# Optimization experiments

Hardware: AMD Instinct MI355X
Metric: run time of the kernel (lower is better)

## Reference

```python
"""One inference step (DEPTH layers) of a hybrid decoder with parallel head groups.

Each layer:
  h = RMSNorm(x)
  [q | f | i | g | u] = h @ w_in                         (one combined input projection)
  head group A (HGRN2, 4 heads, key dim 128, value dim 128):
      f_t = lb + (1-lb)*sigmoid(f), S_t = diag(f_t) S_{t-1} + (1-f_t) outer i_t,
      o_t = S_t^T silu(q_t); per-head RMSNorm; output gate sigmoid(g)
  head group B (multi-scale causal pooling, 4 channel groups, windows 2/4/8/16):
      trailing mean over the window (cumulative-sum form) minus the token,
      per-group linear map, per-channel scale
  x = x + concat(A, B) @ w_out                            (one output projection)
  x = x + CrossAttn(RMSNorm(x), memory K/V)               (4 heads over 256 memory tokens)
  x = x + SwiGLU(RMSNorm(x))
final RMSNorm.

Inputs:
  x_prompt    (BATCH, SEQ, D_MODEL)          positions 0..SEQ-1
  x_sample    (DEC_BATCH, DEC_SEQ, D_MODEL)  positions PAST_LEN..PAST_LEN+DEC_SEQ-1
  mem_prompt  (BATCH, 256, D_MODEL)
  state_hgrn  (DEPTH, DEC_BATCH, 4, 128, 128)   HGRN2 recurrent matrix state
  state_pool  (DEPTH, DEC_BATCH, 15, 512)       last 15 pooling-input rows
  cache_mem_k (DEPTH, DEC_BATCH, 256, 4, 256)   memory keys
  cache_mem_v (DEPTH, DEC_BATCH, 256, 4, 256)   memory values
  weights (leading DEPTH axis; hgrn_lb is a shared (DEPTH+1, 512) table)

Returns the tuple
  (y_prompt        (BATCH, SEQ, D_MODEL),
   y_sample        (DEC_BATCH, DEC_SEQ, D_MODEL),
   new_hgrn_prompt (DEPTH, BATCH, 4, 128, 128),
   new_pool_prompt (DEPTH, BATCH, 15, 512),
   new_mem_k_prompt(DEPTH, BATCH, 256, 4, 256),
   new_mem_v_prompt(DEPTH, BATCH, 256, 4, 256),
   new_hgrn_sample (DEPTH, DEC_BATCH, 4, 128, 128),
   new_pool_sample (DEPTH, DEC_BATCH, 15, 512))
"""
import jax, jax.numpy as jnp
from jax import lax

D_MODEL = 1024
BATCH = 8
SEQ = 2048
DEPTH = 1
DEC_BATCH = 128
DEC_SEQ = 1
PAST_LEN = 16384

MIX_WIDTH = D_MODEL
HGRN_WIDTH = MIX_WIDTH // 2
HGRN_HEADS = 4
HGRN_DK = HGRN_WIDTH // HGRN_HEADS
HGRN_DV = HGRN_WIDTH // HGRN_HEADS
HGRN_CHUNK = 64
POOL_WIDTH = MIX_WIDTH - HGRN_WIDTH
POOL_WINDOWS = (2, 4, 8, 16)
POOL_GROUPS = len(POOL_WINDOWS)
POOL_GROUP_DIM = POOL_WIDTH // POOL_GROUPS
POOL_STATE = max(POOL_WINDOWS) - 1
IN_PROJ = 4 * HGRN_WIDTH + POOL_WIDTH
MEM_LEN = 256
X_HEADS = 4
X_HEAD_DIM = D_MODEL // X_HEADS
D_FF = -(-8 * D_MODEL // (3 * 256)) * 256
EPS = 1e-6


def rmsnorm(x, g):
    xf = x.astype(jnp.float32)
    y = xf * lax.rsqrt(jnp.mean(xf * xf, axis=-1, keepdims=True) + EPS)
    return (y * g.astype(jnp.float32)).astype(x.dtype)


def hgrn2_chunked(q, k, v, logf, s0):
    """q, k, logf: (B, L, H, DK); v: (B, L, H, DV); s0: (B, H, DK, DV) float32.
    Per-token inclusive recurrence evaluated block-wise over chunks of C positions."""
    B, L, H, DK = q.shape
    DV = v.shape[-1]
    C = HGRN_CHUNK if L % HGRN_CHUNK == 0 else L
    n = L // C

    def chunks(a):
        return a.reshape(B, n, C, H, a.shape[-1]).transpose(1, 0, 3, 2, 4)

    causal = jnp.tril(jnp.ones((C, C), dtype=bool))
    mid = (C - 1) // 2

    def step(S, inp):
        qc, kc, vc, lc = inp
        b = jnp.cumsum(lc, axis=2)
        m = b[:, :, mid:mid + 1, :]
        inter = jnp.einsum('bhck,bhkv->bhcv', qc * jnp.exp(b), S)
        a = jnp.einsum('bhck,bhsk->bhcs', qc * jnp.exp(b - m), kc * jnp.exp(m - b))
        intra = jnp.einsum('bhcs,bhsv->bhcv', jnp.where(causal, a, 0.0), vc)
        b_end = b[:, :, -1:, :]
        S = jnp.exp(b_end[:, :, 0, :])[..., None] * S + jnp.einsum(
            'bhck,bhcv->bhkv', kc * jnp.exp(b_end - b), vc)
        return S, inter + intra

    S, o = lax.scan(step, s0, (chunks(q), chunks(k), chunks(v), chunks(logf)))
    return o.transpose(1, 0, 3, 2, 4).reshape(B, L, H, DV), S


def multiscale_pool(u, past, start_pos):
    """u: (B, L, POOL_WIDTH) new rows; past: (B, POOL_STATE, POOL_WIDTH) preceding rows
    (zeros before position 0). Trailing-window mean per channel group minus the token."""
    B, L, _ = u.shape
    P = POOL_STATE
    ext = jnp.concatenate([past.astype(jnp.float32), u.astype(jnp.float32)], axis=1)
    cs = jnp.concatenate([jnp.zeros((B, 1, POOL_WIDTH), jnp.float32),
                          jnp.cumsum(ext, axis=1)], axis=1)
    pos = start_pos + jnp.arange(L)
    outs = []
    for g, w in enumerate(POOL_WINDOWS):
        sl = slice(g * POOL_GROUP_DIM, (g + 1) * POOL_GROUP_DIM)
        hi = cs[:, P + 1:P + 1 + L, sl]
        lo = cs[:, P + 1 - w:P + 1 - w + L, sl]
        cnt = jnp.minimum(pos + 1, w).astype(jnp.float32)[None, :, None]
        outs.append((hi - lo) / cnt)
    return jnp.concatenate(outs, axis=-1) - u.astype(jnp.float32)


def mem_kv(mem, g, w_kv):
    B, M, _ = mem.shape
    kv = rmsnorm(mem, g) @ w_kv
    k, v = jnp.split(kv, 2, axis=-1)
    return (k.reshape(B, M, X_HEADS, X_HEAD_DIM), v.reshape(B, M, X_HEADS, X_HEAD_DIM))


def cross_attend(h, mk, mv, w_q, w_o):
    B, L, _ = h.shape
    q = (h @ w_q).reshape(B, L, X_HEADS, X_HEAD_DIM)
    s = jnp.einsum('blhd,bmhd->bhlm', q.astype(jnp.float32), mk.astype(jnp.float32)) * (X_HEAD_DIM ** -0.5)
    p = jax.nn.softmax(s, axis=-1)
    o = jnp.einsum('bhlm,bmhd->blhd', p, mv.astype(jnp.float32))
    return o.reshape(B, L, D_MODEL).astype(h.dtype) @ w_o


def run_trunk(x, s_hgrn, s_pool, mem_k, mem_v, start_pos, lb_all, g_mix, w_in, hgrn_norm,
              pool_mix, pool_scale, w_out, g_cross, w_cq, w_co, g_ffn, w_ffn_in, w_ffn_out, g_final):
    B, L, _ = x.shape
    new_h, new_p = [], []
    for l in range(DEPTH):
        h = rmsnorm(x, g_mix[l])
        proj = h @ w_in[l]
        qr, fr, ir, gr, u = jnp.split(
            proj, [HGRN_WIDTH, 2 * HGRN_WIDTH, 3 * HGRN_WIDTH, 4 * HGRN_WIDTH], axis=-1)
        lb = lb_all[l]
        zf = fr.astype(jnp.float32)
        logf = jnp.log(lb + (1.0 - lb) * jax.nn.sigmoid(zf))
        kk = (1.0 - lb) * jax.nn.sigmoid(-zf)
        qq = jax.nn.silu(qr.astype(jnp.float32))
        shp = (B, L, HGRN_HEADS, HGRN_DK)
        o, S = hgrn2_chunked(qq.reshape(shp), kk.reshape(shp),
                             ir.astype(jnp.float32).reshape(B, L, HGRN_HEADS, HGRN_DV),
                             logf.reshape(shp), s_hgrn[l].astype(jnp.float32))
        o = o * lax.rsqrt(jnp.mean(o * o, axis=-1, keepdims=True) + EPS)
        o = o * hgrn_norm[l].astype(jnp.float32).reshape(HGRN_HEADS, HGRN_DV)
        y_a = o.reshape(B, L, HGRN_WIDTH) * jax.nn.sigmoid(gr.astype(jnp.float32))
        new_h.append(S.astype(x.dtype))
        past = s_pool[l].astype(u.dtype)
        pooled = multiscale_pool(u, past, start_pos)
        y_b = jnp.einsum('blgc,gcd->blgd',
                         pooled.reshape(B, L, POOL_GROUPS, POOL_GROUP_DIM),
                         pool_mix[l].astype(jnp.float32)).reshape(B, L, POOL_WIDTH)
        y_b = y_b * pool_scale[l].astype(jnp.float32)
        new_p.append(jnp.concatenate([past, u], axis=1)[:, -POOL_STATE:].astype(x.dtype))
        x = x + jnp.concatenate([y_a, y_b], axis=-1).astype(x.dtype) @ w_out[l]
        x = x + cross_attend(rmsnorm(x, g_cross[l]), mem_k[l], mem_v[l], w_cq[l], w_co[l])
        a, bgate = jnp.split(rmsnorm(x, g_ffn[l]) @ w_ffn_in[l], 2, axis=-1)
        x = x + (jax.nn.silu(a) * bgate) @ w_ffn_out[l]
    return rmsnorm(x, g_final), jnp.stack(new_h), jnp.stack(new_p)


def setup_inputs(seed: int = 0) -> dict:
    key = jax.random.key(seed)
    ks = jax.random.split(key, 24)
    f32 = jnp.float32
    nrm = lambda k, s, sc: jax.random.normal(k, s, f32) * sc
    gain = lambda k, s: 1.0 + 0.02 * jax.random.normal(k, s, f32)
    return {
        "x_prompt": nrm(ks[0], (BATCH, SEQ, D_MODEL), 1.0),
        "x_sample": nrm(ks[1], (DEC_BATCH, DEC_SEQ, D_MODEL), 1.0),
        "mem_prompt": nrm(ks[2], (BATCH, MEM_LEN, D_MODEL), 1.0),
        "state_hgrn": nrm(ks[3], (DEPTH, DEC_BATCH, HGRN_HEADS, HGRN_DK, HGRN_DV), 0.3),
        "state_pool": nrm(ks[4], (DEPTH, DEC_BATCH, POOL_STATE, POOL_WIDTH), 1.0),
        "cache_mem_k": nrm(ks[5], (DEPTH, DEC_BATCH, MEM_LEN, X_HEADS, X_HEAD_DIM), 1.0),
        "cache_mem_v": nrm(ks[6], (DEPTH, DEC_BATCH, MEM_LEN, X_HEADS, X_HEAD_DIM), 1.0),
        "g_mix": gain(ks[7], (DEPTH, D_MODEL)),
        "w_in": nrm(ks[8], (DEPTH, D_MODEL, IN_PROJ), D_MODEL ** -0.5),
        "hgrn_lb": nrm(ks[9], (DEPTH + 1, HGRN_WIDTH), 0.1),
        "hgrn_norm": gain(ks[10], (DEPTH, HGRN_WIDTH)),
        "pool_mix": nrm(ks[11], (DEPTH, POOL_GROUPS, POOL_GROUP_DIM, POOL_GROUP_DIM), POOL_GROUP_DIM ** -0.5),
        "pool_scale": gain(ks[12], (DEPTH, POOL_WIDTH)),
        "w_out": nrm(ks[13], (DEPTH, MIX_WIDTH, D_MODEL), MIX_WIDTH ** -0.5),
        "g_mem": gain(ks[14], (DEPTH, D_MODEL)),
        "w_mem_kv": nrm(ks[15], (DEPTH, D_MODEL, 2 * D_MODEL), D_MODEL ** -0.5),
        "g_cross": gain(ks[16], (DEPTH, D_MODEL)),
        "w_cq": nrm(ks[17], (DEPTH, D_MODEL, D_MODEL), D_MODEL ** -0.5),
        "w_co": nrm(ks[18], (DEPTH, D_MODEL, D_MODEL), D_MODEL ** -0.5),
        "g_ffn": gain(ks[19], (DEPTH, D_MODEL)),
        "w_ffn_in": nrm(ks[20], (DEPTH, D_MODEL, 2 * D_FF), D_MODEL ** -0.5),
        "w_ffn_out": nrm(ks[21], (DEPTH, D_FF, D_MODEL), D_FF ** -0.5),
        "g_final": gain(ks[22], (D_MODEL,)),
    }


def reference(x_prompt, x_sample, mem_prompt, state_hgrn, state_pool, cache_mem_k, cache_mem_v,
              g_mix, w_in, hgrn_lb, hgrn_norm, pool_mix, pool_scale, w_out, g_mem, w_mem_kv,
              g_cross, w_cq, w_co, g_ffn, w_ffn_in, w_ffn_out, g_final):
    lb_all = jnp.cumsum(jax.nn.softmax(hgrn_lb.astype(jnp.float32), axis=0), axis=0)
    kv = [mem_kv(mem_prompt, g_mem[l], w_mem_kv[l]) for l in range(DEPTH)]
    new_mem_k = jnp.stack([p[0] for p in kv])
    new_mem_v = jnp.stack([p[1] for p in kv])
    s0_hgrn = jnp.zeros((DEPTH, BATCH, HGRN_HEADS, HGRN_DK, HGRN_DV), x_prompt.dtype)
    s0_pool = jnp.zeros((DEPTH, BATCH, POOL_STATE, POOL_WIDTH), x_prompt.dtype)
    y_prompt, hgrn_p, pool_p = run_trunk(
        x_prompt, s0_hgrn, s0_pool, new_mem_k, new_mem_v, 0, lb_all, g_mix, w_in, hgrn_norm,
        pool_mix, pool_scale, w_out, g_cross, w_cq, w_co, g_ffn, w_ffn_in, w_ffn_out, g_final)
    y_sample, hgrn_s, pool_s = run_trunk(
        x_sample, state_hgrn, state_pool, cache_mem_k, cache_mem_v, PAST_LEN, lb_all, g_mix, w_in,
        hgrn_norm, pool_mix, pool_scale, w_out, g_cross, w_cq, w_co, g_ffn, w_ffn_in, w_ffn_out, g_final)
    return (y_prompt, y_sample, hgrn_p, pool_p, new_mem_k, new_mem_v, hgrn_s, pool_s)
```

## Files before the change

kernel.hip:

```cpp
#include <hip/hip_runtime.h>
#include <hip/hip_cooperative_groups.h>
#include <cstdio>
#include <cstdint>
namespace cg = cooperative_groups;
namespace pg8 {
#define PG8_LAS __attribute__((address_space(3)))
typedef unsigned short bf16_t;
typedef short bf16x8 __attribute__((ext_vector_type(8)));
typedef float f32x4 __attribute__((ext_vector_type(4)));
typedef unsigned u32x4 __attribute__((ext_vector_type(4)));
constexpr int BM = 256, BK = 64, HALF = 128, HTB = HALF * BK * 2  , STAGE_BYTES = 8 * HTB, NXCD = 8, WGM = 8;

__host__ __device__ __forceinline__ int lds_byte(int r, int c) { const int st = (r >> 4) * 2 + (c >> 5), rr = r & 15, cc = c & 31, ob = rr * 64 + cc * 2; return st * 1024 + (ob ^ (((ob >> 9) & 1) << 5)); }
__host__ __device__ __forceinline__ void stage_rc(int b, int& R, int& C) { const int st = b / 1024, sb = b % 1024, swz = sb ^ (((sb >> 9) & 1) << 5); R = (st >> 1) * 16 + swz / 64; C = (st & 1) * 32 + (swz % 64) / 2; }
__host__ __device__ __forceinline__ int perm32(int rho) { const int n = rho >> 4, i = rho & 15; return 8 * (i >> 2) + 4 * n + (i & 3); }

struct Unit { int pm, pn; };
struct Gemm { const bf16_t* A; const bf16_t* Bt; int M, N, K; };

struct StaticOrder {
    int nM, nN, nwg, G, c;
    __host__ __device__ void init(int M, int N, int G_, int c_) { nM = M / BM; nN = N / BM; nwg = nM * nN; G = G_; c = c_; }
    __host__ __device__ bool next(int i, Unit& u) const {
        const long L = (long)i * G + c; if (L >= nwg) return false;
        int wgid = (int)L; { const int q = nwg / NXCD, r = nwg % NXCD, xcd = wgid % NXCD, off = wgid / NXCD; wgid = (xcd < r ? xcd * (q + 1) : r * (q + 1) + (xcd - r) * q) + off; }
        const int nig = WGM * nN, gid = wgid / nig, fm = gid * WGM, gsz = (nM - fm) < WGM ? (nM - fm) : WGM;
        u.pm = fm + ((wgid % nig) % gsz); u.pn = (wgid % nig) / gsz; return true;
    }
    __device__ __forceinline__ void a_ready(const Unit&) const {}
    __device__ __forceinline__ void done(const Unit&) const {}
};

__device__ __forceinline__ unsigned cvt_pk_bf16(float lo, float hi) { unsigned r; asm volatile("v_cvt_pk_bf16_f32 %0, %1, %2" : "=v"(r) : "v"(lo), "v"(hi)); return r; }
typedef unsigned u32x2 __attribute__((ext_vector_type(2)));
__device__ __forceinline__ float sigm(float z) { return 1.0f / (1.0f + __expf(-z)); }
constexpr float RMS_EPS = 1e-6f;

struct EpiInProj {
    static constexpr bool PERM = true, AFTER_DRAIN = false;
    bf16_t *QQ, *KK, *VV, *GG; float *LF, *UU; const float* lbraw;
    __device__ __forceinline__ void operator()(const f32x4 (&acc)[2][2][4][2], const Unit& u, int wr, int wc, int fr, int fq) const {
        const int seg = u.pn >> 1, colt = (u.pn & 1) * 256;
        const int row0 = u.pm * BM + wr * 64 + fr;
#pragma unroll
        for (int bj = 0; bj < 2; ++bj) {
            const int cs = colt + bj * HALF + wc * 32 + 8 * fq;
            float lb[8];
            if (seg == 1) {
#pragma unroll
                for (int j = 0; j < 8; ++j) { const float l0 = lbraw[cs + j], l1 = lbraw[512 + cs + j]; lb[j] = 1.0f / (1.0f + __expf(l1 - l0)); }
            } else {
#pragma unroll
                for (int j = 0; j < 8; ++j) lb[j] = 0.f;
            }
#pragma unroll
            for (int ai = 0; ai < 2; ++ai)
#pragma unroll
                for (int m = 0; m < 4; ++m) {
                    const size_t off = (size_t)(row0 + ai * HALF + m * 16) * 512 + cs;
                    const f32x4 v0 = acc[ai][bj][m][0], v1 = acc[ai][bj][m][1];
                    float z[8] = {v0[0], v0[1], v0[2], v0[3], v1[0], v1[1], v1[2], v1[3]};
                    if (seg == 0) {
#pragma unroll
                        for (int j = 0; j < 8; ++j) z[j] = z[j] * sigm(z[j]);
                        u32x4 w; w.x = cvt_pk_bf16(z[0], z[1]); w.y = cvt_pk_bf16(z[2], z[3]); w.z = cvt_pk_bf16(z[4], z[5]); w.w = cvt_pk_bf16(z[6], z[7]);
                        *(u32x4*)(QQ + off) = w;
                    } else if (seg == 1) {
                        float lf[8], kk[8];
#pragma unroll
                        for (int j = 0; j < 8; ++j) { const float e = __expf(-z[j]); const float sg = 1.0f / (1.0f + e); const float sgn = e / (1.0f + e);
                            lf[j] = __logf(lb[j] + (1.0f - lb[j]) * sg); kk[j] = (1.0f - lb[j]) * sgn; }
                        *(f32x4*)(LF + off) = (f32x4){lf[0], lf[1], lf[2], lf[3]}; *(f32x4*)(LF + off + 4) = (f32x4){lf[4], lf[5], lf[6], lf[7]};
                        u32x4 w; w.x = cvt_pk_bf16(kk[0], kk[1]); w.y = cvt_pk_bf16(kk[2], kk[3]); w.z = cvt_pk_bf16(kk[4], kk[5]); w.w = cvt_pk_bf16(kk[6], kk[7]);
                        *(u32x4*)(KK + off) = w;
                    } else if (seg == 2) {
                        u32x4 w; w.x = cvt_pk_bf16(z[0], z[1]); w.y = cvt_pk_bf16(z[2], z[3]); w.z = cvt_pk_bf16(z[4], z[5]); w.w = cvt_pk_bf16(z[6], z[7]);
                        *(u32x4*)(VV + off) = w;
                    } else if (seg == 3) {
#pragma unroll
                        for (int j = 0; j < 8; ++j) z[j] = sigm(z[j]);
                        u32x4 w; w.x = cvt_pk_bf16(z[0], z[1]); w.y = cvt_pk_bf16(z[2], z[3]); w.z = cvt_pk_bf16(z[4], z[5]); w.w = cvt_pk_bf16(z[6], z[7]);
                        *(u32x4*)(GG + off) = w;
                    } else {
                        *(f32x4*)(UU + off) = v0; *(f32x4*)(UU + off + 4) = v1;
                    }
                }
        }
    }
};

struct EpiMemKV {
    static constexpr bool PERM = true, AFTER_DRAIN = false;
    float *outK, *outV; bf16_t* KB;
    __device__ __forceinline__ void operator()(const f32x4 (&acc)[2][2][4][2], const Unit& u, int wr, int wc, int fr, int fq) const {
        const bool isk = u.pn < 4; float* o = isk ? outK : outV; const int colt = (u.pn & 3) * 256;
        const int row0 = u.pm * BM + wr * 64 + fr;
#pragma unroll
        for (int ai = 0; ai < 2; ++ai)
#pragma unroll
            for (int m = 0; m < 4; ++m)
#pragma unroll
                for (int bj = 0; bj < 2; ++bj) {
                    const size_t off = (size_t)(row0 + ai * HALF + m * 16) * 1024 + colt + bj * HALF + wc * 32 + 8 * fq;
                    const f32x4 v0 = acc[ai][bj][m][0], v1 = acc[ai][bj][m][1];
                    *(f32x4*)(o + off) = v0; *(f32x4*)(o + off + 4) = v1;
                    if (isk) { u32x4 w; w.x = cvt_pk_bf16(v0[0], v0[1]); w.y = cvt_pk_bf16(v0[2], v0[3]); w.z = cvt_pk_bf16(v1[0], v1[1]); w.w = cvt_pk_bf16(v1[2], v1[3]); *(u32x4*)(KB + off) = w; }
                }
    }
};

struct EpiBf16Scale {
    static constexpr bool PERM = true, AFTER_DRAIN = false;
    bf16_t* O; int ldc; const float* ss; float scale;
    __device__ __forceinline__ void operator()(const f32x4 (&acc)[2][2][4][2], const Unit& u, int wr, int wc, int fr, int fq) const {
        const int row0 = u.pm * BM + wr * 64 + fr;
        float ssv[2][4];
#pragma unroll
        for (int ai = 0; ai < 2; ++ai)
#pragma unroll
            for (int m = 0; m < 4; ++m) ssv[ai][m] = ss ? ss[row0 + ai * HALF + m * 16] : 0.f;
#pragma unroll
        for (int ai = 0; ai < 2; ++ai)
#pragma unroll
            for (int m = 0; m < 4; ++m) {
                const int row = row0 + ai * HALF + m * 16;
                const float sc = ss ? scale * __builtin_amdgcn_rsqf(ssv[ai][m] * (1.0f / 1024.0f) + RMS_EPS) : scale;
#pragma unroll
                for (int bj = 0; bj < 2; ++bj) {
                    const size_t off = (size_t)row * ldc + u.pn * BM + bj * HALF + wc * 32 + 8 * fq;
                    const f32x4 v0 = acc[ai][bj][m][0] * sc, v1 = acc[ai][bj][m][1] * sc;
                    u32x4 w; w.x = cvt_pk_bf16(v0[0], v0[1]); w.y = cvt_pk_bf16(v0[2], v0[3]); w.z = cvt_pk_bf16(v1[0], v1[1]); w.w = cvt_pk_bf16(v1[2], v1[3]);
                    *(u32x4*)(O + off) = w;
                }
            }
    }
};

struct EpiResid {
    static constexpr bool PERM = true, AFTER_DRAIN = false;
    const float* baseP; const float* baseS; int base_rows;
    float* out; int out_rows;
    bf16_t* outb; float* ss;
    __device__ __forceinline__ void operator()(const f32x4 (&acc)[2][2][4][2], const Unit& u, int wr, int wc, int fr, int fq) const {
        const int row0 = u.pm * BM + wr * 64 + fr;
#pragma unroll
        for (int ai = 0; ai < 2; ++ai) {
            f32x4 pre[4][2][2];
#pragma unroll
            for (int m = 0; m < 4; ++m) { const int row = row0 + ai * HALF + m * 16;
                const float* bp = row < 16384 ? baseP + (size_t)row * 1024 : baseS + (size_t)(row - 16384) * 1024; const bool bok = row < base_rows;
#pragma unroll
                for (int bj = 0; bj < 2; ++bj) { const int col = u.pn * BM + bj * HALF + wc * 32 + 8 * fq;
                    pre[m][bj][0] = (f32x4){0.f, 0.f, 0.f, 0.f}; pre[m][bj][1] = pre[m][bj][0];
                    if (bok) { pre[m][bj][0] = *(const f32x4*)(bp + col); pre[m][bj][1] = *(const f32x4*)(bp + col + 4); } } }
#pragma unroll
            for (int m = 0; m < 4; ++m) {
                const int row = row0 + ai * HALF + m * 16; const bool ook = row < out_rows;
                float s = 0.f;
#pragma unroll
                for (int bj = 0; bj < 2; ++bj) {
                    const int col = u.pn * BM + bj * HALF + wc * 32 + 8 * fq;
                    const f32x4 v0 = acc[ai][bj][m][0] + pre[m][bj][0], v1 = acc[ai][bj][m][1] + pre[m][bj][1];
                    s += (v0[0] * v0[0] + v0[1] * v0[1]) + (v0[2] * v0[2] + v0[3] * v0[3]) + (v1[0] * v1[0] + v1[1] * v1[1]) + (v1[2] * v1[2] + v1[3] * v1[3]);
                    if (ook) { *(f32x4*)(out + (size_t)row * 1024 + col) = v0; *(f32x4*)(out + (size_t)row * 1024 + col + 4) = v1; }
                    if (outb) { u32x4 w; w.x = cvt_pk_bf16(v0[0], v0[1]); w.y = cvt_pk_bf16(v0[2], v0[3]); w.z = cvt_pk_bf16(v1[0], v1[1]); w.w = cvt_pk_bf16(v1[2], v1[3]); *(u32x4*)(outb + (size_t)row * 1024 + col) = w; }
                }
                s += __shfl_xor(s, 16); s += __shfl_xor(s, 32);
                if (fq == 0) atomicAdd(ss + row, s);
            }
        }
    }
};

struct EpiSwiGLU {
    static constexpr bool PERM = true, AFTER_DRAIN = false;
    bf16_t* ACT; const float* ss;
    __device__ __forceinline__ void operator()(const f32x4 (&acc)[2][2][4][2], const Unit& u, int wr, int wc, int fr, int fq) const {
        const int row0 = u.pm * BM + wr * 64 + fr;
        float ssv[2][4];
#pragma unroll
        for (int ai = 0; ai < 2; ++ai)
#pragma unroll
            for (int m = 0; m < 4; ++m) ssv[ai][m] = ss[row0 + ai * HALF + m * 16];
#pragma unroll
        for (int ai = 0; ai < 2; ++ai)
#pragma unroll
            for (int m = 0; m < 4; ++m) {
                const int row = row0 + ai * HALF + m * 16;
                const float r = __builtin_amdgcn_rsqf(ssv[ai][m] * (1.0f / 1024.0f) + RMS_EPS);
#pragma unroll
                for (int bj = 0; bj < 2; ++bj) {
                    const int J = u.pn * 128 + bj * 64 + wc * 16 + 4 * fq;
                    const f32x4 a = acc[ai][bj][m][0] * r, b = acc[ai][bj][m][1] * r;
                    float o[4];
#pragma unroll
                    for (int j = 0; j < 4; ++j) o[j] = a[j] * sigm(a[j]) * b[j];
                    u32x2 w; w.x = cvt_pk_bf16(o[0], o[1]); w.y = cvt_pk_bf16(o[2], o[3]);
                    *(u32x2*)(ACT + (size_t)row * 2816 + J) = w;
                }
            }
    }
};

template <class Epi, class Sched, bool ALIGN_EPI = false, bool SP2 = false>
__device__ __forceinline__ void gemm_phase(PG8_LAS unsigned char* lds, const Gemm g, const Sched& S, const Epi& E) {
    const int tid = threadIdx.x, wid = __builtin_amdgcn_readfirstlane(tid >> 6), lane = tid & 63, wr = wid >> 2, wc = wid & 3, fr = lane & 15, fq = lane >> 4;
    const int K = g.K, nt = K / BK;
    unsigned voffA[2], voffB[2];
#pragma unroll
    for (int i = 0; i < 2; ++i) { int R, C; stage_rc(tid * 16 + i * 8192, R, C); const int Rb = Epi::PERM ? ((R & ~31) + perm32(R & 31)) : R;
        voffA[i] = (unsigned)(R * K + C) * 2u; voffB[i] = (unsigned)(Rb * K + C) * 2u; }
    const size_t kstep = (size_t)(BK * 2);
    const size_t hstep = (size_t)HALF * K * 2;
    const size_t tstep = 2 * hstep;
    const unsigned ldsw = (unsigned)wid * 1024u;
    const int aoff = lds_byte(wr * 64 + fr, fq * 8), boff = lds_byte(wc * 32 + fr, fq * 8);
#define PG8_SA(b, h) (((b) * 2 + (h)) * HTB)
#define PG8_SB(b, h) ((4 + (b) * 2 + (h)) * HTB)
#define PG8_STAGE(bufoff, gbase, voff) do { _Pragma("unroll") for (int _i = 0; _i < 2; ++_i) \
        __builtin_amdgcn_global_load_lds((const unsigned*)((const char*)(gbase) + (voff)[_i]), (PG8_LAS unsigned*)(lds + (bufoff) + ldsw + _i * 8192), 16, 0, 0); } while (0)
#define PG8_LDA(dst, b, h) do { _Pragma("unroll") for (int m = 0; m < 4; ++m) _Pragma("unroll") for (int k = 0; k < 2; ++k) dst[m][k] = *(const PG8_LAS bf16x8*)(lds + PG8_SA(b, h) + aoff + m * 2048 + k * 1024); } while (0)
#define PG8_LDB(dst, b, h) do { _Pragma("unroll") for (int n = 0; n < 2; ++n) _Pragma("unroll") for (int k = 0; k < 2; ++k) dst[n][k] = *(const PG8_LAS bf16x8*)(lds + PG8_SB(b, h) + boff + n * 2048 + k * 1024); } while (0)
#define PG8_MMA(ai, bj, At, Bt) do { __builtin_amdgcn_s_setprio(1); _Pragma("unroll") for (int m = 0; m < 4; ++m) _Pragma("unroll") for (int n = 0; n < 2; ++n) _Pragma("unroll") for (int k = 0; k < 2; ++k) \
        acc[ai][bj][m][n] = __builtin_amdgcn_mfma_f32_16x16x32_bf16(Bt[n][k], At[m][k], acc[ai][bj][m][n], 0, 0, 0); __builtin_amdgcn_s_setprio(0); } while (0)
#define PG8_WAIT_V(n) asm volatile("s_waitcnt vmcnt(" #n ")" ::: "memory")
#define PG8_WAIT_L(n) asm volatile("s_waitcnt lgkmcnt(" #n ")" ::: "memory")
#define PG8_BAR __builtin_amdgcn_s_barrier()
#define PG8_SCHED __builtin_amdgcn_sched_barrier(0)
    Unit cur, nxt; int ui = 0;
    if (!S.next(0, cur)) return;
    f32x4 acc[2][2][4][2];
#pragma unroll
    for (int a = 0; a < 2; ++a)
#pragma unroll
        for (int b = 0; b < 2; ++b)
#pragma unroll
            for (int m = 0; m < 4; ++m)
#pragma unroll
                for (int n = 0; n < 2; ++n) acc[a][b][m][n] = (f32x4){0.f, 0.f, 0.f, 0.f};
    bf16x8 At[4][2], B0[2][2], B1[2][2];
    const char* cA = (const char*)g.A + (size_t)cur.pm * tstep; const char* cB = (const char*)g.Bt + (size_t)cur.pn * tstep;
    S.a_ready(cur);
    if constexpr (SP2) {
        PG8_STAGE(PG8_SB(0, 0), cB, voffB); PG8_STAGE(PG8_SB(0, 1), cB + hstep, voffB); PG8_STAGE(PG8_SA(0, 0), cA, voffA); PG8_STAGE(PG8_SA(0, 1), cA + hstep, voffA);
        if (wr == 1) PG8_BAR;
        PG8_WAIT_V(2); PG8_BAR;
        PG8_STAGE(PG8_SB(1, 0), cB + kstep, voffB); PG8_STAGE(PG8_SA(1, 0), cA + kstep, voffA); PG8_STAGE(PG8_SB(1, 1), cB + hstep + kstep, voffB);
        PG8_WAIT_V(6); PG8_BAR;
    } else {
        PG8_STAGE(PG8_SB(0, 0), cB, voffB); PG8_STAGE(PG8_SA(0, 0), cA, voffA); PG8_STAGE(PG8_SB(0, 1), cB + hstep, voffB); PG8_STAGE(PG8_SA(0, 1), cA + hstep, voffA);
        if (wr == 1) PG8_BAR;
        PG8_WAIT_V(4); PG8_BAR;
        PG8_STAGE(PG8_SB(1, 0), cB + kstep, voffB); PG8_STAGE(PG8_SA(1, 0), cA + kstep, voffA); PG8_STAGE(PG8_SB(1, 1), cB + hstep + kstep, voffB);
        PG8_WAIT_V(6); PG8_BAR;
    }
    for (;;) {
        const bool has_next = S.next(ui + 1, nxt);
        const char* nA = has_next ? (const char*)g.A + (size_t)nxt.pm * tstep : cA; const char* nB = has_next ? (const char*)g.Bt + (size_t)nxt.pn * tstep : cB;
        for (int t = 0; t < nt; t += 2) {
            const bool last = (t == nt - 2);
            const char* a1 = cA + (size_t)(t + 1) * kstep;
            const char* a2 = last ? nA : cA + (size_t)(t + 2) * kstep; const char* b2 = last ? nB : cB + (size_t)(t + 2) * kstep;
            const char* a3 = a2 + kstep; const char* b3 = b2 + kstep;
            if (last && has_next) S.a_ready(nxt);
            if constexpr (SP2) {
            PG8_LDB(B0, 0, 0); PG8_LDB(B1, 0, 1); PG8_SCHED; PG8_LDA(At, 0, 0); PG8_STAGE(PG8_SA(1, 1), a1 + hstep, voffA);
            PG8_WAIT_V(8); PG8_WAIT_L(0); PG8_BAR; PG8_MMA(0, 0, At, B0); PG8_MMA(0, 1, At, B1); PG8_BAR; PG8_SCHED;
            PG8_LDA(At, 0, 1); PG8_STAGE(PG8_SB(0, 0), b2, voffB); PG8_STAGE(PG8_SB(0, 1), b2 + hstep, voffB); PG8_STAGE(PG8_SA(0, 0), a2, voffA);
            PG8_WAIT_V(8); PG8_WAIT_L(0); PG8_BAR; PG8_MMA(1, 0, At, B0); PG8_MMA(1, 1, At, B1); PG8_BAR; PG8_SCHED;
            PG8_LDB(B0, 1, 0); PG8_LDB(B1, 1, 1); PG8_SCHED; PG8_LDA(At, 1, 0); PG8_STAGE(PG8_SA(0, 1), a2 + hstep, voffA);
            PG8_WAIT_V(8); PG8_WAIT_L(0); PG8_BAR; PG8_MMA(0, 0, At, B0); PG8_MMA(0, 1, At, B1); PG8_BAR; PG8_SCHED;
            PG8_LDA(At, 1, 1); PG8_STAGE(PG8_SB(1, 0), b3, voffB); PG8_STAGE(PG8_SB(1, 1), b3 + hstep, voffB); PG8_STAGE(PG8_SA(1, 0), a3, voffA);
            PG8_WAIT_V(8); PG8_WAIT_L(0); PG8_BAR; PG8_MMA(1, 0, At, B0); PG8_MMA(1, 1, At, B1); PG8_BAR; PG8_SCHED;
            } else {
            PG8_LDB(B0, 0, 0); PG8_SCHED; PG8_LDA(At, 0, 0); PG8_STAGE(PG8_SA(1, 1), a1 + hstep, voffA);
            PG8_WAIT_L(8); PG8_BAR; PG8_WAIT_L(0); PG8_MMA(0, 0, At, B0); PG8_BAR; PG8_SCHED;
            PG8_LDB(B1, 0, 1); PG8_STAGE(PG8_SB(0, 0), b2, voffB);
            PG8_BAR; PG8_WAIT_L(0); PG8_MMA(0, 1, At, B1); PG8_BAR;
            PG8_LDA(At, 0, 1); PG8_STAGE(PG8_SA(0, 0), a2, voffA);
            PG8_BAR; PG8_WAIT_L(0); PG8_MMA(1, 0, At, B0); PG8_BAR; PG8_SCHED;
            PG8_STAGE(PG8_SB(0, 1), b2 + hstep, voffB);
            PG8_WAIT_V(6); PG8_BAR; PG8_MMA(1, 1, At, B1); PG8_BAR;
            PG8_LDB(B0, 1, 0); PG8_SCHED; PG8_LDA(At, 1, 0); PG8_STAGE(PG8_SA(0, 1), a2 + hstep, voffA);
            PG8_WAIT_L(8); PG8_BAR; PG8_WAIT_L(0); PG8_MMA(0, 0, At, B0); PG8_BAR; PG8_SCHED;
            PG8_LDB(B1, 1, 1); PG8_STAGE(PG8_SB(1, 0), b3, voffB);
            PG8_BAR; PG8_WAIT_L(0); PG8_MMA(0, 1, At, B1); PG8_BAR;
            PG8_LDA(At, 1, 1); PG8_STAGE(PG8_SA(1, 0), a3, voffA);
            PG8_BAR; PG8_WAIT_L(0); PG8_MMA(1, 0, At, B0); PG8_BAR; PG8_SCHED;
            PG8_STAGE(PG8_SB(1, 1), b3 + hstep, voffB);
            PG8_WAIT_V(6); PG8_BAR; PG8_MMA(1, 1, At, B1); PG8_BAR;
            }
        }
        if constexpr (ALIGN_EPI) { if (wr == 0) PG8_BAR; }
        if constexpr (!Epi::AFTER_DRAIN) { E(acc, cur, wr, wc, fr, fq); S.done(cur); }
        if (!has_next) break;
#pragma unroll
        for (int a = 0; a < 2; ++a)
#pragma unroll
            for (int b = 0; b < 2; ++b)
#pragma unroll
                for (int m = 0; m < 4; ++m)
#pragma unroll
                    for (int n = 0; n < 2; ++n) acc[a][b][m][n] = (f32x4){0.f, 0.f, 0.f, 0.f};
        cur = nxt; cA = nA; cB = nB; ++ui;
        if constexpr (ALIGN_EPI) { if (wr == 1) PG8_BAR; }
    }
    PG8_WAIT_V(0);
    if constexpr (!ALIGN_EPI) { if (wr == 0) PG8_BAR; }
    PG8_BAR;
    if constexpr (Epi::AFTER_DRAIN) { E.fused(acc, cur, wr, wc, fr, fq, lds, wid, lane); S.done(cur); }
#undef PG8_SA
#undef PG8_SB
#undef PG8_STAGE
#undef PG8_LDA
#undef PG8_LDB
#undef PG8_MMA
#undef PG8_WAIT_V
#undef PG8_WAIT_L
#undef PG8_BAR
#undef PG8_SCHED
}
}
#define LAS __attribute__((address_space(3)))
#define XB_TMO      128
#define XB_XCNT(j)  (256  + 64 * (j))
#define XB_XSUB(j)  (1280 + 64 * (j))
#define XB_XGEN(j)  (2304 + 64 * (j))
#define XB_TOP      3328
#define XB_TOPGEN   3392
#define XCD_BAR_WORDS 3456
#define XB_SPIN_CAP (1u << 18)

__device__ __forceinline__ unsigned xb_ld(unsigned* p)              { return __hip_atomic_load(p, __ATOMIC_RELAXED, __HIP_MEMORY_SCOPE_AGENT); }
__device__ __forceinline__ unsigned xb_add(unsigned* p, unsigned v) { return __hip_atomic_fetch_add(p, v, __ATOMIC_RELAXED, __HIP_MEMORY_SCOPE_AGENT); }
__device__ __forceinline__ unsigned xb_xcc_id() { return (unsigned)__builtin_amdgcn_s_getreg((3 << 11) | 20) & 0xFu; }
#define XB_SPIN(cond, bar) do { unsigned _sp = 0; while (cond) { __builtin_amdgcn_s_sleep(1); \
    if ((++_sp & 255u) == 0u) { if (xb_ld(&(bar)[XB_TMO])) break; if (_sp > XB_SPIN_CAP) { atomicAdd(&(bar)[XB_TMO], 1u); break; } } } } while (0)

struct XcdBarrier {
    unsigned* bar; unsigned x;
    volatile LAS unsigned* st;
};

__device__ __forceinline__ XcdBarrier xcd_barrier_post(unsigned* bar, volatile LAS unsigned* st) {
    XcdBarrier b; b.bar = bar; b.x = xb_xcc_id(); b.st = st;
    if (threadIdx.x == 0) (void)xb_add(&bar[XB_XCNT(b.x)], 1u);
    return b;
}
__device__ __forceinline__ void xcd_barrier_complete(unsigned* bar, unsigned x, unsigned& nloc, unsigned& nx) {
    const unsigned G = gridDim.x * gridDim.y * gridDim.z;
    unsigned sum, cnt, mine, sp = 0u;
    for (;;) {
        sum = 0u; cnt = 0u; mine = 0u;
#pragma unroll
        for (unsigned j = 0; j < 16; ++j) { const unsigned c = xb_ld(&bar[XB_XCNT(j)]); sum += c; cnt += (c > 0u) ? 1u : 0u; mine = (j == x) ? c : mine; }
        if (sum == G) break;
        __builtin_amdgcn_s_sleep(1);
        if ((++sp & 255u) == 0u) { if (xb_ld(&bar[XB_TMO])) break; if (sp > XB_SPIN_CAP) { atomicAdd(&bar[XB_TMO], 1u); break; } }
    }
    nloc = mine > 0u ? mine : 1u; nx = cnt > 0u ? cnt : 1u;
}

__device__ __forceinline__ void xcd_barrier(const XcdBarrier& b) {
    asm volatile("s_waitcnt vmcnt(0)" ::: "memory");
    __syncthreads();
    if (threadIdx.x == 0) {
        unsigned* bar = b.bar;
        __builtin_amdgcn_s_waitcnt(0);
        unsigned nloc = b.st[0], nx = b.st[1];
        if (nloc == 0u) { xcd_barrier_complete(bar, b.x, nloc, nx); b.st[0] = nloc; b.st[1] = nx; }
        const unsigned old = xb_add(&bar[XB_XSUB(b.x)], 1u);
        const unsigned gen = old / nloc;
        if (old + 1u == (gen + 1u) * nloc) {
            __builtin_amdgcn_fence(__ATOMIC_RELEASE, "agent");
            asm volatile("s_waitcnt vmcnt(0)" ::: "memory");
            const unsigned og = xb_add(&bar[XB_TOP], 1u);
            const unsigned tg = og / nx;
            if (og + 1u == (tg + 1u) * nx) xb_add(&bar[XB_TOPGEN], 1u);
            else XB_SPIN(xb_ld(&bar[XB_TOPGEN]) == tg, bar);
            __builtin_amdgcn_fence(__ATOMIC_ACQUIRE, "agent");
            xb_add(&bar[XB_XGEN(b.x)], 1u);
            asm volatile("s_waitcnt vmcnt(0)" ::: "memory");
        } else {
            XB_SPIN(xb_ld(&bar[XB_XGEN(b.x)]) == gen, bar);
            __builtin_amdgcn_fence(__ATOMIC_ACQUIRE, "agent");
            asm volatile("s_waitcnt vmcnt(0)" ::: "memory");
        }
    }
    __syncthreads();
}

using pg8::bf16_t; using pg8::f32x4; using pg8::u32x4; using pg8::bf16x8;
typedef unsigned u32x2v __attribute__((ext_vector_type(2)));
constexpr int DM = 1024, NPR = 16384, NSM = 128, MT = 16640, NVALID = 16512, SEQ = 2048;
constexpr int HW = 512, NIN = 2560, DFF = 2816, NFF2 = 5632, MEMR = 2048;
constexpr float EPS = 1e-6f;
constexpr int NTHREADS = 512;
constexpr int LDS_BYTES = 147456;

constexpr size_t O_YP = 0, O_YS = 16777216, O_HP = 16908288, O_PP = 17432576, O_MK = 17494016, O_MV = 19591168, O_HS = 21688320, O_PS = 30076928;

constexpr size_t MiB = 1u << 20;
constexpr size_t WS_SS1 = 0, WS_SS2 = 128 * 1024, WS_SS3 = 256 * 1024, WS_BAR = 512 * 1024, BAR_BYTES = 16384;
constexpr size_t WS_WIN = 1 * MiB, WS_WOUT = 6 * MiB, WS_WCQ = 8 * MiB, WS_WCO = 10 * MiB, WS_WFFI = 12 * MiB, WS_WFFO = 23 * MiB, WS_WKV = 29 * MiB, WS_PMIX = 33 * MiB;
constexpr size_t WS_MEMH = 34 * MiB, WS_KB = 38 * MiB, WS_VT = 42 * MiB, WS_DEC = 46 * MiB;
constexpr size_t WS_H0 = 47 * MiB;
constexpr size_t WS_MIX = 80 * MiB;
constexpr size_t WS_X1 = 113 * MiB;
constexpr size_t WS_Q = 178 * MiB;
constexpr size_t WS_O = 211 * MiB;
constexpr size_t WS_SL = 244 * MiB;
constexpr size_t WS_A = 309 * MiB;
constexpr size_t WS_QQ = WS_A, WS_KK = WS_A + 17 * MiB, WS_VV = WS_A + 34 * MiB, WS_GG = WS_A + 51 * MiB, WS_LF = WS_A + 68 * MiB, WS_UU = WS_A + 101 * MiB;
constexpr size_t WS_END = 443 * MiB;

struct Args { const float* in[23]; float* out; unsigned char* ws; int ph_lo, ph_hi; };

__device__ __forceinline__ unsigned f2bf(float f) { unsigned u = __builtin_bit_cast(unsigned, f); return (u + 0x7fffu + ((u >> 16) & 1u)) >> 16; }
__device__ __forceinline__ unsigned pk2(float lo, float hi) { return f2bf(lo) | (f2bf(hi) << 16); }
__device__ __forceinline__ float bf2f(unsigned h) { return __uint_as_float(h << 16); }
__device__ __forceinline__ float bfe(const u32x4& v, int j) { const unsigned w = v[j >> 1]; return (j & 1) ? __uint_as_float(w & 0xffff0000u) : __uint_as_float(w << 16); }
__device__ __forceinline__ unsigned short bfr(const u32x4& v, int j) { const unsigned w = v[j >> 1]; return (unsigned short)((j & 1) ? (w >> 16) : (w & 0xffffu)); }
__device__ __forceinline__ float wave_sum(float v) {
#pragma unroll
    for (int o = 1; o < 64; o <<= 1) v += __shfl_xor(v, o);
    return v;
}
#define MFMA16(a, b, c) __builtin_amdgcn_mfma_f32_16x16x32_bf16((a), (b), (c), 0, 0, 0)

template <int MODE>
__device__ __forceinline__ void tr_item(const float* W, int K, int N, bf16_t* WT, const float* gk, float* scr, int item, int lane) {
    const int nblk = N / 32, kb = item / nblk, nb = item % nblk, k0 = 64 * kb, n0 = 32 * nb;
    float wv[32];
#pragma unroll
    for (int i = 0; i < 32; ++i) { const int kk = 2 * i + (lane >> 5); wv[i] = W[(size_t)(k0 + kk) * N + n0 + (lane & 31)]; }
#pragma unroll
    for (int i = 0; i < 32; ++i) { const int kk = 2 * i + (lane >> 5); scr[kk * 33 + (lane & 31)] = wv[i]; }
    asm volatile("s_waitcnt lgkmcnt(0)" ::: "memory");
    const int c = lane & 7;
    float g8[8];
#pragma unroll
    for (int i = 0; i < 8; ++i) g8[i] = gk ? gk[k0 + 8 * c + i] : 1.0f;
#pragma unroll
    for (int j = 0; j < 4; ++j) { const int n = (lane >> 3) + 8 * j; const float* s = scr + (8 * c) * 33 + n;
        u32x4 o; o.x = pk2(s[0 * 33] * g8[0], s[1 * 33] * g8[1]); o.y = pk2(s[2 * 33] * g8[2], s[3 * 33] * g8[3]); o.z = pk2(s[4 * 33] * g8[4], s[5 * 33] * g8[5]); o.w = pk2(s[6 * 33] * g8[6], s[7 * 33] * g8[7]);
        int row = n0 + n;
        if (MODE == 1) { const int half = row >= DFF ? 1 : 0; const int J = row - half * DFF;
            row = 256 * (J >> 7) + 128 * ((J >> 6) & 1) + 32 * ((J >> 4) & 3) + 8 * ((J >> 2) & 3) + 4 * half + (J & 3); }
        *(u32x4*)(WT + (size_t)row * K + k0 + 8 * c) = o; }
    asm volatile("s_waitcnt lgkmcnt(0)" ::: "memory");
}
__device__ __forceinline__ void rms_row_to_bf16(const float* xrow, const float* g, bf16_t* orow, int lane) {
    const f32x4* xr = (const f32x4*)xrow + lane; const f32x4* gr = (const f32x4*)g + lane;
    f32x4 v[4]; float s = 0.f;
#pragma unroll
    for (int j = 0; j < 4; ++j) { v[j] = xr[64 * j]; s += (v[j].x * v[j].x + v[j].y * v[j].y) + (v[j].z * v[j].z + v[j].w * v[j].w); }
    const float rstd = 1.0f / sqrtf(wave_sum(s) * (1.f / DM) + EPS);
    unsigned long long* o8 = (unsigned long long*)orow + lane;
#pragma unroll
    for (int j = 0; j < 4; ++j) { const f32x4 gg = gr[64 * j];
        o8[64 * j] = (unsigned long long)pk2(v[j].x * rstd * gg.x, v[j].y * rstd * gg.y) | ((unsigned long long)pk2(v[j].z * rstd * gg.z, v[j].w * rstd * gg.w) << 32); }
}
__device__ __forceinline__ void rms_row2_to_bf16(const float* xrow, const float* g, bf16_t* orow, int lane) {
    const f32x4* xr = (const f32x4*)xrow + lane; const f32x4* gr = (const f32x4*)g + lane;
    f32x4 v[2][4]; float s[2] = {0.f, 0.f};
#pragma unroll
    for (int r = 0; r < 2; ++r)
#pragma unroll
        for (int j = 0; j < 4; ++j) v[r][j] = xr[r * 256 + 64 * j];
#pragma unroll
    for (int r = 0; r < 2; ++r)
#pragma unroll
        for (int j = 0; j < 4; ++j) s[r] += (v[r][j].x * v[r][j].x + v[r][j].y * v[r][j].y) + (v[r][j].z * v[r][j].z + v[r][j].w * v[r][j].w);
#pragma unroll
    for (int r = 0; r < 2; ++r) { const float rstd = 1.0f / sqrtf(wave_sum(s[r]) * (1.f / DM) + EPS); unsigned long long* o8 = (unsigned long long*)(orow + (size_t)r * DM) + lane;
#pragma unroll
        for (int j = 0; j < 4; ++j) { const f32x4 gg = gr[64 * j];
            o8[64 * j] = (unsigned long long)pk2(v[r][j].x * rstd * gg.x, v[r][j].y * rstd * gg.y) | ((unsigned long long)pk2(v[r][j].z * rstd * gg.z, v[r][j].w * rstd * gg.w) << 32); } }
}
__device__ __forceinline__ void p0_prologue(const Args& A, unsigned char* lds, int G) {
    const int tid = threadIdx.x, lane = tid & 63, wave = tid >> 6;
    float* scr = (float*)(lds + wave * 16384);
    unsigned char* ws = A.ws;
    const int gw = blockIdx.x * 8 + wave, NGW = G * 8;
    constexpr int I_IN = 16 * 80, I_OUT = 16 * 32, I_CQ = 16 * 32, I_CO = 16 * 32, I_FFI = 16 * 176, I_FFO = 44 * 32, I_KV = 16 * 64, I_PM = 4 * 8;
    constexpr int NITEMS = I_IN + I_OUT + I_CQ + I_CO + I_FFI + I_FFO + I_KV + I_PM;
    for (int it = gw; it < NITEMS; it += NGW) {
        int r = it;
        if (r < I_IN) { tr_item<0>(A.in[8], DM, NIN, (bf16_t*)(ws + WS_WIN), nullptr, scr, r, lane); continue; } r -= I_IN;
        if (r < I_OUT) { tr_item<0>(A.in[13], DM, DM, (bf16_t*)(ws + WS_WOUT), nullptr, scr, r, lane); continue; } r -= I_OUT;
        if (r < I_CQ) { tr_item<0>(A.in[17], DM, DM, (bf16_t*)(ws + WS_WCQ), A.in[16], scr, r, lane); continue; } r -= I_CQ;
        if (r < I_CO) { tr_item<0>(A.in[18], DM, DM, (bf16_t*)(ws + WS_WCO), nullptr, scr, r, lane); continue; } r -= I_CO;
        if (r < I_FFI) { tr_item<1>(A.in[20], DM, NFF2, (bf16_t*)(ws + WS_WFFI), A.in[19], scr, r, lane); continue; } r -= I_FFI;
        if (r < I_FFO) { tr_item<0>(A.in[21], DFF, DM, (bf16_t*)(ws + WS_WFFO), nullptr, scr, r, lane); continue; } r -= I_FFO;
        if (r < I_KV) { tr_item<0>(A.in[15], DM, 2 * DM, (bf16_t*)(ws + WS_WKV), nullptr, scr, r, lane); continue; } r -= I_KV;
        { const int g = r >> 3; tr_item<0>(A.in[11] + (size_t)g * 128 * 128, 128, 128, (bf16_t*)(ws + WS_PMIX) + (size_t)g * 128 * 128, nullptr, scr, r & 7, lane); }
    }
    bf16_t* H0 = (bf16_t*)(ws + WS_H0);
    for (int m = gw * 2; m < NVALID; m += NGW * 2) { const float* xr = m < NPR ? A.in[0] + (size_t)m * DM : A.in[1] + (size_t)(m - NPR) * DM; rms_row2_to_bf16(xr, A.in[7], H0 + (size_t)m * DM, lane); }
    bf16_t* MEMH = (bf16_t*)(ws + WS_MEMH);
    for (int m = gw; m < MEMR; m += NGW) rms_row_to_bf16(A.in[2] + (size_t)m * DM, A.in[14], MEMH + (size_t)m * DM, lane);
    const int gt = blockIdx.x * NTHREADS + tid, NGT = G * NTHREADS;
    for (int i = gt; i < (MT - NVALID) * DM / 8; i += NGT) { const u32x4 z = {0u, 0u, 0u, 0u};
        ((u32x4*)(ws + WS_H0) + (size_t)NVALID * DM / 8)[i] = z; ((u32x4*)(ws + WS_MIX) + (size_t)NVALID * DM / 8)[i] = z; ((u32x4*)(ws + WS_O) + (size_t)NVALID * DM / 8)[i] = z; }
    for (int i = gt; i < MT; i += NGT) { ((float*)(ws + WS_SS1))[i] = 0.f; ((float*)(ws + WS_SS2))[i] = 0.f; ((float*)(ws + WS_SS3))[i] = 0.f; }
}

constexpr int BS = 129;
constexpr int L_BC = 0, L_TOT = 33024, L_QM = 35072, L_KM = 52480, L_VT = 69888, L_SP = 88320, L_AL = 123136, L_PART = 132352, L_EM = 132864;
constexpr size_t WS_SPT = WS_X1;
__device__ __forceinline__ void hgrn_lf_load(f32x4 (&lf)[4], const float* LF, int R0, int C0, int t) {
#pragma unroll
    for (int i = 0; i < 4; ++i) { const int idx = i * 512 + t, s = idx >> 5, k4 = idx & 31; lf[i] = *(const f32x4*)(LF + (size_t)(R0 + s) * HW + C0 + k4 * 4); }
}
__device__ __forceinline__ void hgrn_cumsum(const f32x4 (&lf)[4], float* Bc, float* tot, int t) {
#pragma unroll
    for (int i = 0; i < 4; ++i) { const int idx = i * 512 + t, s = idx >> 5, k4 = idx & 31; const f32x4 v = lf[i];
        float* d = Bc + s * BS + k4 * 4; d[0] = v[0]; d[1] = v[1]; d[2] = v[2]; d[3] = v[3]; }
    __syncthreads();
    const int seg = t >> 7, k = t & 127; float run = 0.f;
#pragma unroll
    for (int i = 0; i < 16; ++i) { run += Bc[(seg * 16 + i) * BS + k]; Bc[(seg * 16 + i) * BS + k] = run; }
    tot[seg * 128 + k] = run;
    __syncthreads();
    float off = 0.f;
#pragma unroll
    for (int j = 0; j < 3; ++j) off += (j < seg) ? tot[j * 128 + k] : 0.f;
#pragma unroll
    for (int i = 0; i < 16; ++i) Bc[(seg * 16 + i) * BS + k] += off;
    __syncthreads();
}
__device__ __forceinline__ void hgrn_local_unit(const Args& A, unsigned char* lds, int unit) {
    const int t = threadIdx.x, w = t >> 6, l = t & 63, lr = l & 15, lq = l >> 4;
    const int bh = unit >> 5, c = unit & 31, b = bh >> 2, h = bh & 3, R0 = b * SEQ + c * 64, C0 = h * 128;
    unsigned char* ws = A.ws;
    float* Bc = (float*)(lds + L_BC); float* tot = (float*)(lds + L_TOT);
    bf16_t* kdT = (bf16_t*)(lds + L_QM); bf16_t* vT = (bf16_t*)(lds + L_VT);
    const bf16_t* KK = (const bf16_t*)(ws + WS_KK); const bf16_t* VV = (const bf16_t*)(ws + WS_VV);
    f32x4 lf[4]; u32x4 kkr[2], vvr[2];
    hgrn_lf_load(lf, (const float*)(ws + WS_LF), R0, C0, t);
#pragma unroll
    for (int i = 0; i < 2; ++i) { const int k0 = (w + 8 * i) * 8; kkr[i] = *(const u32x4*)(KK + (size_t)(R0 + l) * HW + C0 + k0); vvr[i] = *(const u32x4*)(VV + (size_t)(R0 + l) * HW + C0 + k0); }
    hgrn_cumsum(lf, Bc, tot, t);
#pragma unroll
    for (int i = 0; i < 2; ++i) { const int s = l, k0 = (w + 8 * i) * 8;
        const u32x4 kk = kkr[i], vv = vvr[i];
#pragma unroll
        for (int j = 0; j < 8; ++j) { const float e = __expf(Bc[63 * BS + k0 + j] - Bc[s * BS + k0 + j]);
            kdT[(k0 + j) * 72 + s] = (bf16_t)f2bf(bfe(kk, j) * e); vT[(k0 + j) * 72 + s] = bfr(vv, j); } }
    __syncthreads();
    f32x4 acc[8];
#pragma unroll
    for (int i = 0; i < 8; ++i) acc[i] = (f32x4){0.f, 0.f, 0.f, 0.f};
#pragma unroll
    for (int ks = 0; ks < 2; ++ks) { const bf16x8 a = *(const bf16x8*)(kdT + (16 * w + lr) * 72 + ks * 32 + lq * 8);
#pragma unroll
        for (int vt = 0; vt < 8; ++vt) { const bf16x8 bb = *(const bf16x8*)(vT + (16 * vt + lr) * 72 + ks * 32 + lq * 8); acc[vt] = MFMA16(a, bb, acc[vt]); } }
    float* SLT = (float*)(ws + WS_SL) + (size_t)unit * 16384;
#pragma unroll
    for (int vt = 0; vt < 8; ++vt) *(f32x4*)(SLT + (16 * vt + lr) * 128 + 16 * w + lq * 4) = acc[vt];
    if (t < 128) ((float*)(ws + WS_DEC))[unit * 128 + t] = __expf(Bc[63 * BS + t]);
    __syncthreads();
}
__device__ __forceinline__ void hgrn_out_unit(const Args& A, unsigned char* lds, int unit) {
    const int t = threadIdx.x, w = t >> 6, l = t & 63, lr = l & 15, lq = l >> 4;
    const int bh = unit >> 5, c = unit & 31, b = bh >> 2, h = bh & 3, R0 = b * SEQ + c * 64, C0 = h * 128;
    unsigned char* ws = A.ws;
    float* Bc = (float*)(lds + L_BC); float* tot = (float*)(lds + L_TOT); float* part = (float*)(lds + L_PART); float* em = (float*)(lds + L_EM);
    bf16_t* qm = (bf16_t*)(lds + L_QM); bf16_t* km = (bf16_t*)(lds + L_KM); bf16_t* vT = (bf16_t*)(lds + L_VT); bf16_t* spT = (bf16_t*)(lds + L_SP); bf16_t* aL = (bf16_t*)(lds + L_AL);
    const bf16_t* QQ = (const bf16_t*)(ws + WS_QQ); const bf16_t* KK = (const bf16_t*)(ws + WS_KK); const bf16_t* VV = (const bf16_t*)(ws + WS_VV);
    f32x4 lf[4]; u32x4 qqr[2], kkr[2], vvr[2], spr[4], ggr[2];
    hgrn_lf_load(lf, (const float*)(ws + WS_LF), R0, C0, t);
#pragma unroll
    for (int i = 0; i < 2; ++i) { const int idx = (i * 512 + t) * 8, s = idx >> 7, k0 = idx & 127; const size_t go = (size_t)(R0 + s) * HW + C0 + k0; qqr[i] = *(const u32x4*)(QQ + go); kkr[i] = *(const u32x4*)(KK + go);
        vvr[i] = *(const u32x4*)(VV + (size_t)(R0 + l) * HW + C0 + (w + 8 * i) * 8); }
    {   const bf16_t* SPT = (const bf16_t*)(ws + WS_SPT) + (size_t)unit * 16384;
#pragma unroll
        for (int i = 0; i < 4; ++i) { const int idx = i * 512 + t; spr[i] = *(const u32x4*)(SPT + (idx >> 4) * 128 + (idx & 15) * 8); }
#pragma unroll
        for (int hh = 0; hh < 2; ++hh) ggr[hh] = *(const u32x4*)((const bf16_t*)(ws + WS_GG) + (size_t)(R0 + (t >> 3)) * HW + C0 + (t & 7) * 16 + hh * 8); }
    hgrn_cumsum(lf, Bc, tot, t);
    if (t < 128) em[t] = __expf(Bc[31 * BS + t]);
#pragma unroll
    for (int i = 0; i < 2; ++i) { const int idx = (i * 512 + t) * 8, s = idx >> 7, k0 = idx & 127;
        const u32x4 qq = qqr[i], kk = kkr[i];
        float qv[8], kv[8];
#pragma unroll
        for (int j = 0; j < 8; ++j) { const float d = Bc[s * BS + k0 + j] - Bc[31 * BS + k0 + j]; qv[j] = bfe(qq, j) * __expf(d); kv[j] = bfe(kk, j) * __expf(-d); }
        u32x4 o; o.x = pk2(qv[0], qv[1]); o.y = pk2(qv[2], qv[3]); o.z = pk2(qv[4], qv[5]); o.w = pk2(qv[6], qv[7]); *(u32x4*)(qm + s * 136 + k0) = o;
        o.x = pk2(kv[0], kv[1]); o.y = pk2(kv[2], kv[3]); o.z = pk2(kv[4], kv[5]); o.w = pk2(kv[6], kv[7]); *(u32x4*)(km + s * 136 + k0) = o; }
#pragma unroll
    for (int i = 0; i < 2; ++i) { const int s = l, k0 = (w + 8 * i) * 8; const u32x4 vv = vvr[i];
#pragma unroll
        for (int j = 0; j < 8; ++j) vT[(k0 + j) * 72 + s] = bfr(vv, j); }
    __syncthreads();
    {
#pragma unroll
        for (int i = 0; i < 4; ++i) { const int idx = i * 512 + t, v = idx >> 4, k0 = (idx & 15) * 8; const u32x4 sv = spr[i];
            u32x4 o; o.x = pk2(bfe(sv, 0) * em[k0], bfe(sv, 1) * em[k0 + 1]); o.y = pk2(bfe(sv, 2) * em[k0 + 2], bfe(sv, 3) * em[k0 + 3]); o.z = pk2(bfe(sv, 4) * em[k0 + 4], bfe(sv, 5) * em[k0 + 5]); o.w = pk2(bfe(sv, 6) * em[k0 + 6], bfe(sv, 7) * em[k0 + 7]);
            *(u32x4*)(spT + v * 136 + k0) = o; } }
    {
        const int ct = w & 3;
        f32x4 a2[2]; a2[0] = (f32x4){0.f, 0.f, 0.f, 0.f}; a2[1] = a2[0];
#pragma unroll
        for (int ks = 0; ks < 4; ++ks) { const bf16x8 a = *(const bf16x8*)(qm + (16 * ct + lr) * 136 + ks * 32 + lq * 8);
#pragma unroll
            for (int i = 0; i < 2; ++i) { const int st = (w >> 2) * 2 + i; const bf16x8 bb = *(const bf16x8*)(km + (16 * st + lr) * 136 + ks * 32 + lq * 8); a2[i] = MFMA16(a, bb, a2[i]); } }
#pragma unroll
        for (int i = 0; i < 2; ++i) { const int st = (w >> 2) * 2 + i, s = 16 * st + lr;
#pragma unroll
            for (int r = 0; r < 4; ++r) { const int cc = 16 * ct + lq * 4 + r; aL[cc * 72 + s] = (bf16_t)f2bf(s <= cc ? a2[i][r] : 0.f); } }
    }
    __syncthreads();
    const int ct = w & 3, vh = w >> 2;
    f32x4 o4[4];
#pragma unroll
    for (int i = 0; i < 4; ++i) o4[i] = (f32x4){0.f, 0.f, 0.f, 0.f};
#pragma unroll
    for (int ks = 0; ks < 4; ++ks) { const bf16x8 a = *(const bf16x8*)(qm + (16 * ct + lr) * 136 + ks * 32 + lq * 8);
#pragma unroll
        for (int i = 0; i < 4; ++i) { const int vt = vh * 4 + i; const bf16x8 bb = *(const bf16x8*)(spT + (16 * vt + lr) * 136 + ks * 32 + lq * 8); o4[i] = MFMA16(a, bb, o4[i]); } }
#pragma unroll
    for (int ks = 0; ks < 2; ++ks) { const bf16x8 a = *(const bf16x8*)(aL + (16 * ct + lr) * 72 + ks * 32 + lq * 8);
#pragma unroll
        for (int i = 0; i < 4; ++i) { const int vt = vh * 4 + i; const bf16x8 bb = *(const bf16x8*)(vT + (16 * vt + lr) * 72 + ks * 32 + lq * 8); o4[i] = MFMA16(a, bb, o4[i]); } }
    float* ost = (float*)(lds + L_BC);
#pragma unroll
    for (int r = 0; r < 4; ++r) { float s = 0.f;
#pragma unroll
        for (int i = 0; i < 4; ++i) { s += o4[i][r] * o4[i][r]; ost[(16 * ct + lq * 4 + r) * 132 + (vh * 4 + i) * 16 + lr] = o4[i][r]; }
        s += __shfl_xor(s, 1); s += __shfl_xor(s, 2); s += __shfl_xor(s, 4); s += __shfl_xor(s, 8);
        if (lr == 0) part[vh * 64 + 16 * ct + lq * 4 + r] = s; }
    __syncthreads();
    {   const float* hn = A.in[10]; bf16_t* MIX = (bf16_t*)(ws + WS_MIX);
        const int cc = t >> 3, v0 = (t & 7) * 16; const float rstd = __builtin_amdgcn_rsqf((part[cc] + part[64 + cc]) * (1.0f / 128.0f) + EPS);
#pragma unroll
        for (int hh = 0; hh < 2; ++hh) { const int v = v0 + hh * 8; const u32x4 g8 = ggr[hh];
            const f32x4 oa = *(const f32x4*)(ost + cc * 132 + v), ob = *(const f32x4*)(ost + cc * 132 + v + 4), na = *(const f32x4*)(hn + C0 + v), nb = *(const f32x4*)(hn + C0 + v + 4);
            u32x4 o; o.x = pk2(oa[0] * rstd * na[0] * bfe(g8, 0), oa[1] * rstd * na[1] * bfe(g8, 1)); o.y = pk2(oa[2] * rstd * na[2] * bfe(g8, 2), oa[3] * rstd * na[3] * bfe(g8, 3));
            o.z = pk2(ob[0] * rstd * nb[0] * bfe(g8, 4), ob[1] * rstd * nb[1] * bfe(g8, 5)); o.w = pk2(ob[2] * rstd * nb[2] * bfe(g8, 6), ob[3] * rstd * nb[3] * bfe(g8, 7));
            *(u32x4*)(MIX + (size_t)(R0 + cc) * DM + C0 + v) = o; } }
    __syncthreads();
}
__device__ __forceinline__ void hgrn_scan(const Args& A, int G) {
    const f32x4* SLT = (const f32x4*)(A.ws + WS_SL); const f32x4* DEC4 = (const f32x4*)(A.ws + WS_DEC); u32x2v* SPT = (u32x2v*)(A.ws + WS_SPT); float* outp = A.out + O_HP;
    for (int e = blockIdx.x * NTHREADS + threadIdx.x; e < 32 * 4096; e += G * NTHREADS) { const int bh = e >> 12, i4 = e & 4095, v = i4 >> 5, k4 = i4 & 31;
        f32x4 S = (f32x4){0.f, 0.f, 0.f, 0.f};
        const f32x4* p = SLT + (size_t)bh * 32 * 4096 + i4; u32x2v* q = SPT + (size_t)bh * 32 * 4096 + i4; const f32x4* dp = DEC4 + (size_t)bh * 32 * 32 + k4;
#pragma unroll
        for (int hf = 0; hf < 2; ++hf) { f32x4 loc[16], dd[16];
#pragma unroll
            for (int c = 0; c < 16; ++c) { loc[c] = p[(size_t)(hf * 16 + c) * 4096]; dd[c] = dp[(hf * 16 + c) * 32]; }
#pragma unroll
            for (int c = 0; c < 16; ++c) { u32x2v o; o.x = pk2(S[0], S[1]); o.y = pk2(S[2], S[3]); q[(size_t)(hf * 16 + c) * 4096] = o; S = S * dd[c] + loc[c]; } }
        float* ob = outp + (size_t)bh * 16384 + (k4 * 4) * 128 + v; ob[0] = S[0]; ob[128] = S[1]; ob[256] = S[2]; ob[384] = S[3]; }
}
__device__ __forceinline__ void pool_states(const Args& A, int G) {
    const float* UU = (const float*)(A.ws + WS_UU);
    const int gt = blockIdx.x * NTHREADS + threadIdx.x, NGT = G * NTHREADS;
    for (int i = gt; i < 8 * 15 * 512; i += NGT) { const int cch = i & 511, j = (i >> 9) % 15, b = i / (15 * 512); A.out[O_PP + i] = UU[(size_t)(b * SEQ + 2033 + j) * HW + cch]; }
    for (int i = gt; i < 128 * 15 * 512; i += NGT) { const int cch = i & 511, j = (i >> 9) % 15, b = i / (15 * 512);
        A.out[O_PS + i] = (j < 14) ? A.in[4][(size_t)(b * 15 + j + 1) * 512 + cch] : UU[(size_t)(NPR + b) * HW + cch]; }
}
__device__ __forceinline__ void hgrn_sample_unit(const Args& A, unsigned char* lds, int unit) {
    const int t = threadIdx.x, b = unit >> 2, h = unit & 3, row = NPR + b, C0 = h * 128;
    unsigned char* ws = A.ws;
    float* qs = (float*)lds; float* ks = qs + 128; float* fs = ks + 128; float* vs = fs + 128; float* po = vs + 128;
    float* red = po + 16 * 128;
    const float* S0 = A.in[3] + (size_t)unit * 16384; float* S1 = A.out + O_HS + (size_t)unit * 16384;
    f32x4 sreg[8];
#pragma unroll
    for (int i = 0; i < 8; ++i) sreg[i] = *(const f32x4*)(S0 + ((t >> 5) * 8 + i) * 128 + (t & 31) * 4);
    if (t < 128) { const size_t go = (size_t)row * HW + C0 + t;
        qs[t] = bf2f(((const bf16_t*)(ws + WS_QQ))[go]); ks[t] = bf2f(((const bf16_t*)(ws + WS_KK))[go]); fs[t] = __expf(((const float*)(ws + WS_LF))[go]); vs[t] = bf2f(((const bf16_t*)(ws + WS_VV))[go]); }
    __syncthreads();
    const int v4 = t & 31, kg = t >> 5;
    const f32x4 vv = *(const f32x4*)(vs + v4 * 4);
    f32x4 o = (f32x4){0.f, 0.f, 0.f, 0.f};
#pragma unroll
    for (int i = 0; i < 8; ++i) { const int k = kg * 8 + i; const f32x4 s = sreg[i]; const f32x4 sn = s * fs[k] + vv * ks[k]; *(f32x4*)(S1 + k * 128 + v4 * 4) = sn; o += sn * qs[k]; }
    *(f32x4*)(po + kg * 128 + v4 * 4) = o;
    __syncthreads();
    float ov = 0.f;
    if (t < 128) {
#pragma unroll
        for (int i = 0; i < 16; ++i) ov += po[i * 128 + t];
        const float sq = wave_sum(ov * ov); if ((t & 63) == 0) red[t >> 6] = sq; }
    __syncthreads();
    if (t < 128) { const float rstd = __builtin_amdgcn_rsqf((red[0] + red[1]) * (1.0f / 128.0f) + EPS); const float g = bf2f(((const bf16_t*)(ws + WS_GG))[(size_t)row * HW + C0 + t]);
        ((bf16_t*)(ws + WS_MIX))[(size_t)row * DM + C0 + t] = (bf16_t)f2bf(ov * rstd * A.in[10][C0 + t] * g); }
    __syncthreads();
}

constexpr int LP_EXT = 0, LP_PL = 40448, LP_MX = 57856;
__device__ __forceinline__ void pool_unit(const Args& A, unsigned char* lds, int unit) {
    const int t = threadIdx.x, w = t >> 6, l = t & 63, lr = l & 15, lq = l >> 4;
    const int tt = unit >> 2, g = unit & 3, win = 2 << g;
    unsigned char* ws = A.ws;
    float* ext = (float*)(lds + LP_EXT); bf16_t* pl = (bf16_t*)(lds + LP_PL); bf16_t* mx = (bf16_t*)(lds + LP_MX);
    const float* UU = (const float*)(ws + WS_UU);
    u32x4 mreg[4]; f32x4 ereg[5];
    {
        const bf16_t* PM = (const bf16_t*)(ws + WS_PMIX) + (size_t)g * 16384;
#pragma unroll
        for (int i = 0; i < 4; ++i) { const int idx = i * 512 + t, d = idx >> 4, c8 = idx & 15; mreg[i] = *(const u32x4*)(PM + d * 128 + c8 * 8); }
        { const int b = tt >> 5, t0 = (tt & 31) * 64;
#pragma unroll
            for (int i5 = 0; i5 < 5; ++i5) { const int idx = i5 * 512 + t, i = idx >> 5, c4 = idx & 31; const int tp = t0 - 15 + i;
                ereg[i5] = (f32x4){0.f, 0.f, 0.f, 0.f}; if (idx < 79 * 32 && tp >= 0) ereg[i5] = *(const f32x4*)(UU + (size_t)(b * SEQ + tp) * HW + g * 128 + c4 * 4); } }
#pragma unroll
        for (int i = 0; i < 4; ++i) { const int idx = i * 512 + t, d = idx >> 4, c8 = idx & 15; *(u32x4*)(mx + d * 136 + c8 * 8) = mreg[i]; }
    }
    int rowbase;
    {
        const int b = tt >> 5, t0 = (tt & 31) * 64; rowbase = b * SEQ + t0;
#pragma unroll
        for (int i5 = 0; i5 < 5; ++i5) { const int idx = i5 * 512 + t, i = idx >> 5, c4 = idx & 31; if (idx < 79 * 32) *(f32x4*)(ext + i * 128 + c4 * 4) = ereg[i5]; }
        __syncthreads();
        const int cch = t & 127, tg = t >> 7;
#pragma unroll 4
        for (int i = 0; i < 16; ++i) { const int tok = tg * 16 + i; float s = 0.f;
            for (int j = 0; j < win; ++j) s += ext[(15 + tok - j) * 128 + cch];
            const int cnt = min(t0 + tok + 1, win);
            pl[tok * 136 + cch] = (bf16_t)f2bf(s / (float)cnt - ext[(15 + tok) * 128 + cch]); }
    }
    __syncthreads();
    const int ct = w & 3, dh = w >> 2;
    f32x4 o4[4];
#pragma unroll
    for (int i = 0; i < 4; ++i) o4[i] = (f32x4){0.f, 0.f, 0.f, 0.f};
#pragma unroll
    for (int ks = 0; ks < 4; ++ks) { const bf16x8 a = *(const bf16x8*)(pl + (16 * ct + lr) * 136 + ks * 32 + lq * 8);
#pragma unroll
        for (int i = 0; i < 4; ++i) { const int dt = dh * 4 + i; const bf16x8 bb = *(const bf16x8*)(mx + (16 * dt + lr) * 136 + ks * 32 + lq * 8); o4[i] = MFMA16(a, bb, o4[i]); } }
    bf16_t* MIX = (bf16_t*)(ws + WS_MIX); const float* psc = A.in[12];
    float* ost = (float*)(lds + LP_EXT);
#pragma unroll
    for (int i = 0; i < 4; ++i) { const int d = (dh * 4 + i) * 16 + lr; const float sc = psc[g * 128 + d];
#pragma unroll
        for (int r = 0; r < 4; ++r) ost[(16 * ct + lq * 4 + r) * 132 + d] = o4[i][r] * sc; }
    __syncthreads();
    {   const int tok = t >> 3, d0 = (t & 7) * 16;
#pragma unroll
        for (int hh = 0; hh < 2; ++hh) { const f32x4 oa = *(const f32x4*)(ost + tok * 132 + d0 + hh * 8), ob = *(const f32x4*)(ost + tok * 132 + d0 + hh * 8 + 4);
            u32x4 o; o.x = pk2(oa[0], oa[1]); o.y = pk2(oa[2], oa[3]); o.z = pk2(ob[0], ob[1]); o.w = pk2(ob[2], ob[3]);
            *(u32x4*)(MIX + (size_t)(rowbase + tok) * DM + 512 + g * 128 + d0 + hh * 8) = o; } }
    __syncthreads();
}

__device__ __forceinline__ void pool_sample_unit(const Args& A, unsigned char* lds, int unit) {
    const int t = threadIdx.x, w = t >> 6, l = t & 63, lr = l & 15, lq = l >> 4;
    const int su = unit >> 2, g = unit & 3, win = 2 << g;
    unsigned char* ws = A.ws;
    bf16_t* pl = (bf16_t*)(lds + LP_PL); bf16_t* mx = (bf16_t*)(lds + LP_MX);
    const float* UU = (const float*)(ws + WS_UU);
    const bf16_t* PM = (const bf16_t*)(ws + WS_PMIX) + (size_t)g * 16384;
    u32x4 mreg[4];
#pragma unroll
    for (int i = 0; i < 4; ++i) { const int idx = i * 512 + t, d = idx >> 4, c8 = idx & 15; mreg[i] = *(const u32x4*)(PM + d * 128 + c8 * 8); }
    const int cch = t & 127, sq = t >> 7;
    const float psc_w = A.in[12][g * 128 + 16 * w + lr];
#pragma unroll
    for (int i = 0; i < 4; ++i) { const int tok = sq * 4 + i, sb = su * 16 + tok; const float uv = UU[(size_t)(NPR + sb) * HW + g * 128 + cch];
        float pv[15];
#pragma unroll
        for (int j = 0; j < 15; ++j) pv[j] = A.in[4][(size_t)(sb * 15 + j) * 512 + g * 128 + cch];
        float sacc = uv;
#pragma unroll
        for (int j = 0; j < 15; ++j) sacc += (j >= 16 - win) ? pv[j] : 0.f;
        pl[tok * 136 + cch] = (bf16_t)f2bf(sacc / (float)win - uv); }
#pragma unroll
    for (int i = 0; i < 4; ++i) { const int idx = i * 512 + t, d = idx >> 4, c8 = idx & 15; *(u32x4*)(mx + d * 136 + c8 * 8) = mreg[i]; }
    __syncthreads();
    f32x4 acc = (f32x4){0.f, 0.f, 0.f, 0.f};
#pragma unroll
    for (int ks = 0; ks < 4; ++ks) { const bf16x8 a = *(const bf16x8*)(pl + lr * 136 + ks * 32 + lq * 8); const bf16x8 bb = *(const bf16x8*)(mx + (16 * w + lr) * 136 + ks * 32 + lq * 8); acc = MFMA16(a, bb, acc); }
    bf16_t* MIX = (bf16_t*)(ws + WS_MIX);
#pragma unroll
    for (int r = 0; r < 4; ++r) MIX[(size_t)(NPR + su * 16 + lq * 4 + r) * DM + 512 + g * 128 + 16 * w + lr] = (bf16_t)f2bf(acc[r] * psc_w);
    __syncthreads();
}

__device__ __forceinline__ void attn_prompt_unit(const Args& A, unsigned char* lds, int unit) {
    const int t = threadIdx.x, w = t >> 6, l = t & 63, lr = l & 15, lq = l >> 4;
    const int qt = unit & 15, h = (unit >> 4) & 3, b = unit >> 6;
    unsigned char* ws = A.ws;
    const bf16_t* Q = (const bf16_t*)(ws + WS_Q); const bf16_t* KB = (const bf16_t*)(ws + WS_KB); const bf16_t* VT = (const bf16_t*)(ws + WS_VT); bf16_t* O = (bf16_t*)(ws + WS_O);
    const int R0 = b * SEQ + qt * 128 + 16 * w;
    bf16_t* CB = (bf16_t*)lds;
    bf16_t* Pw = (bf16_t*)(lds + 73728) + w * (16 * 264);
    const bf16_t* kg = KB + (size_t)(b * 256) * DM + h * 256;
    const bf16_t* vg = VT + (size_t)(h * 256) * MEMR + b * 256;
    u32x4 stg[4];
#define AT_LOADK(c) _Pragma("unroll") for (int i_ = 0; i_ < 4; ++i_) { const int idx_ = i_ * 512 + t; stg[i_] = *(const u32x4*)(kg + (size_t)((c) * 64 + (idx_ >> 5)) * DM + (idx_ & 31) * 8); }
#define AT_LOADV(c) _Pragma("unroll") for (int i_ = 0; i_ < 4; ++i_) { const int idx_ = i_ * 512 + t; stg[i_] = *(const u32x4*)(vg + (size_t)(idx_ >> 3) * MEMR + (c) * 64 + (idx_ & 7) * 8); }
#define AT_STOREK(bf) _Pragma("unroll") for (int i_ = 0; i_ < 4; ++i_) { const int idx_ = i_ * 512 + t; *(u32x4*)(CB + (bf) * 18432 + (idx_ >> 5) * 264 + (idx_ & 31) * 8) = stg[i_]; }
#define AT_STOREV(bf) _Pragma("unroll") for (int i_ = 0; i_ < 4; ++i_) { const int idx_ = i_ * 512 + t; *(u32x4*)(CB + (bf) * 18432 + (idx_ >> 3) * 72 + (idx_ & 7) * 8) = stg[i_]; }
    AT_LOADK(0);
    bf16x8 qa[8];
#pragma unroll
    for (int ks = 0; ks < 8; ++ks) qa[ks] = *(const bf16x8*)(Q + (size_t)(R0 + lr) * DM + h * 256 + ks * 32 + lq * 8);
    AT_STOREK(0);
    __syncthreads();
    f32x4 sacc[16]; f32x4 oacc[16]; bf16x8 pa[8]; float rinv[4];
#pragma unroll
    for (int st = 0; st < 8; ++st) {
        if (st + 1 < 4) { AT_LOADK(st + 1); } else if (st + 1 < 8) { AT_LOADV(st - 3); }
        const bf16_t* cb = CB + (st & 1) * 18432;
        if (st < 4) {
#pragma unroll
            for (int nt = 0; nt < 4; ++nt) { f32x4 acc = (f32x4){0.f, 0.f, 0.f, 0.f};
#pragma unroll
                for (int ks = 0; ks < 8; ++ks) { const bf16x8 bb = *(const bf16x8*)(cb + (nt * 16 + lr) * 264 + ks * 32 + lq * 8); acc = MFMA16(qa[ks], bb, acc); }
                sacc[st * 4 + nt] = acc; __builtin_amdgcn_sched_barrier(0); }
        } else {
            if (st == 4) {
#pragma unroll
                for (int r = 0; r < 4; ++r) { float mx = sacc[0][r];
#pragma unroll
                    for (int nt = 1; nt < 16; ++nt) mx = fmaxf(mx, sacc[nt][r]);
                    mx = fmaxf(mx, __shfl_xor(mx, 1)); mx = fmaxf(mx, __shfl_xor(mx, 2)); mx = fmaxf(mx, __shfl_xor(mx, 4)); mx = fmaxf(mx, __shfl_xor(mx, 8));
                    float sum = 0.f;
#pragma unroll
                    for (int nt = 0; nt < 16; ++nt) { const float p = __builtin_amdgcn_exp2f(sacc[nt][r] - mx); sum += p; Pw[(lq * 4 + r) * 264 + nt * 16 + lr] = (bf16_t)f2bf(p); }
                    sum += __shfl_xor(sum, 1); sum += __shfl_xor(sum, 2); sum += __shfl_xor(sum, 4); sum += __shfl_xor(sum, 8);
                    rinv[r] = 1.0f / sum; }
                asm volatile("s_waitcnt lgkmcnt(0)" ::: "memory");
#pragma unroll
                for (int ks = 0; ks < 8; ++ks) pa[ks] = *(const bf16x8*)(Pw + lr * 264 + ks * 32 + lq * 8);
#pragma unroll
                for (int dt = 0; dt < 16; ++dt) oacc[dt] = (f32x4){0.f, 0.f, 0.f, 0.f};
            }
            const int c = st - 4;
#pragma unroll
            for (int dt = 0; dt < 16; ++dt)
#pragma unroll
                for (int k2 = 0; k2 < 2; ++k2) { const bf16x8 bb = *(const bf16x8*)(cb + (dt * 16 + lr) * 72 + k2 * 32 + lq * 8); oacc[dt] = MFMA16(pa[c * 2 + k2], bb, oacc[dt]); if (k2 == 1 && (dt & 1)) __builtin_amdgcn_sched_barrier(0); }
        }
        if (st + 1 < 4) { AT_STOREK((st + 1) & 1); } else if (st + 1 < 8) { AT_STOREV((st + 1) & 1); }
        __syncthreads();
    }
#pragma unroll
    for (int dt = 0; dt < 16; ++dt)
#pragma unroll
        for (int r = 0; r < 4; ++r) Pw[(lq * 4 + r) * 264 + dt * 16 + lr] = (bf16_t)f2bf(oacc[dt][r] * rinv[r]);
    asm volatile("s_waitcnt lgkmcnt(0)" ::: "memory");
#pragma unroll
    for (int i = 0; i < 8; ++i) { const int idx = i * 64 + l, row = idx >> 5, c8 = idx & 31; *(u32x4*)(O + (size_t)(R0 + row) * DM + h * 256 + c8 * 8) = *(const u32x4*)(Pw + row * 264 + c8 * 8); }
    asm volatile("s_waitcnt lgkmcnt(0)" ::: "memory");
#undef AT_LOADK
#undef AT_LOADV
#undef AT_STOREK
#undef AT_STOREV
}
__device__ __forceinline__ void attn_sample_unit(const Args& A, unsigned char* lds, int unit) {
    const int t = threadIdx.x, w = t >> 6, l = t & 63;
    const int b = unit >> 2, h = unit & 3;
    unsigned char* ws = A.ws;
    float* qs = (float*)lds; float* sc = qs + 256; float* red = sc + 256; float* po = red + 16;
    if (t < 256) qs[t] = bf2f(((const bf16_t*)(ws + WS_Q))[(size_t)(NPR + b) * DM + h * 256 + t]);
    __syncthreads();
    const float* Kc = A.in[5] + (size_t)b * 256 * 1024 + h * 256; const float* Vc = A.in[6] + (size_t)b * 256 * 1024 + h * 256;
    {
        const int rl = l >> 4, c16 = l & 15;
        f32x4 q4[4];
#pragma unroll
        for (int i = 0; i < 4; ++i) q4[i] = *(const f32x4*)(qs + i * 64 + c16 * 4);
#pragma unroll 4
        for (int p = 0; p < 8; ++p) { const int m = p * 32 + w * 4 + rl; const float* kr = Kc + (size_t)m * 1024; float s = 0.f;
#pragma unroll
            for (int i = 0; i < 4; ++i) { const f32x4 kv = *(const f32x4*)(kr + i * 64 + c16 * 4); s += (kv[0] * q4[i][0] + kv[1] * q4[i][1]) + (kv[2] * q4[i][2] + kv[3] * q4[i][3]); }
            s += __shfl_xor(s, 1); s += __shfl_xor(s, 2); s += __shfl_xor(s, 4); s += __shfl_xor(s, 8);
            if (c16 == 0) sc[m] = s; }
    }
    __syncthreads();
    if (t < 256) { float v = sc[t]; float mx = v;
#pragma unroll
        for (int o = 1; o < 64; o <<= 1) mx = fmaxf(mx, __shfl_xor(mx, o));
        if (l == 0) red[w] = mx; }
    __syncthreads();
    const float gmx = fmaxf(fmaxf(red[0], red[1]), fmaxf(red[2], red[3]));
    float pv = 0.f;
    if (t < 256) { pv = __builtin_amdgcn_exp2f(sc[t] - gmx); const float s = wave_sum(pv); if (l == 0) red[8 + w] = s; }
    __syncthreads();
    if (t < 256) sc[t] = pv;
    const float inv = 1.0f / ((red[8] + red[9]) + (red[10] + red[11]));
    __syncthreads();
    {
        f32x4 o = (f32x4){0.f, 0.f, 0.f, 0.f};
#pragma unroll 8
        for (int i = 0; i < 32; ++i) { const int m = w * 32 + i; const f32x4 vv = *(const f32x4*)(Vc + (size_t)m * 1024 + l * 4); o += vv * sc[m]; }
        *(f32x4*)(po + w * 256 + l * 4) = o;
    }
    __syncthreads();
    if (t < 256) { float o = 0.f;
#pragma unroll
        for (int i = 0; i < 8; ++i) o += po[i * 256 + t];
        ((bf16_t*)(ws + WS_O))[(size_t)(NPR + b) * DM + h * 256 + t] = (bf16_t)f2bf(o * inv); }
    __syncthreads();
}

template <int KIND>
__device__ __forceinline__ void sample_gemm(unsigned char* lds, const bf16_t* Asm, int lda, const bf16_t* Bt, int K, int unit, const float* base, float* out, bf16_t* outb, float* ss, float scale) {
    const int t = threadIdx.x, w = t >> 6, l = t & 63, lr = l & 15, lq = l >> 4;
    const int rb = unit & 3, cb = unit >> 2, kw = K >> 3, k0 = w * kw, nks = kw >> 5;
    f32x4 acc[2]; acc[0] = (f32x4){0.f, 0.f, 0.f, 0.f}; acc[1] = acc[0];
    const bf16_t* bp = Bt + (size_t)(cb * 16 + lr) * K + k0 + lq * 8;
    const bf16_t* ap = Asm + (size_t)(rb * 32 + lr) * lda + k0 + lq * 8;
#pragma unroll 2
    for (int ks = 0; ks < nks; ++ks) { const bf16x8 bb = *(const bf16x8*)(bp + ks * 32); const bf16x8 a0 = *(const bf16x8*)(ap + ks * 32), a1 = *(const bf16x8*)(ap + (size_t)16 * lda + ks * 32);
        acc[0] = MFMA16(a0, bb, acc[0]); acc[1] = MFMA16(a1, bb, acc[1]); }
    float* red = (float*)lds;
#pragma unroll
    for (int i = 0; i < 2; ++i)
#pragma unroll
        for (int r = 0; r < 4; ++r) red[(w * 32 + i * 16 + lq * 4 + r) * 16 + lr] = acc[i][r];
    __syncthreads();
    const int row = t >> 4, col = t & 15, grow = rb * 32 + row, gcol = cb * 16 + col;
    float v = 0.f;
#pragma unroll
    for (int i = 0; i < 8; ++i) v += red[(i * 32 + row) * 16 + col];
    if (KIND == 0) { const float val = base[(size_t)grow * DM + gcol] + v; out[(size_t)grow * DM + gcol] = val; if (outb) outb[(size_t)grow * DM + gcol] = (bf16_t)f2bf(val);
        float sq = val * val; sq += __shfl_xor(sq, 1); sq += __shfl_xor(sq, 2); sq += __shfl_xor(sq, 4); sq += __shfl_xor(sq, 8);
        if (col == 0) atomicAdd(ss + grow, sq);
    } else { const float rstd = __builtin_amdgcn_rsqf(ss[grow] * (1.0f / DM) + EPS); outb[(size_t)grow * DM + gcol] = (bf16_t)f2bf(v * rstd * scale); }
    __syncthreads();
}

__device__ __forceinline__ void final_norm(const Args& A, int G) {
    const int lane = threadIdx.x & 63, gw = blockIdx.x * 8 + (threadIdx.x >> 6), NGW = G * 8;
    const float* ss = (const float*)(A.ws + WS_SS3); const f32x4* gr = (const f32x4*)A.in[22] + lane;
    f32x4 gg[4];
#pragma unroll
    for (int j = 0; j < 4; ++j) gg[j] = gr[64 * j];
    for (int m0 = gw * 4; m0 < NVALID; m0 += NGW * 4) {
        f32x4 v[4][4]; float sv[4];
#pragma unroll
        for (int r = 0; r < 4; ++r) { sv[r] = ss[m0 + r]; const f32x4* xr = (const f32x4*)(A.out + (size_t)(m0 + r) * DM) + lane;
#pragma unroll
            for (int j = 0; j < 4; ++j) v[r][j] = xr[64 * j]; }
#pragma unroll
        for (int r = 0; r < 4; ++r) { const float rstd = 1.0f / sqrtf(sv[r] * (1.f / DM) + EPS); f32x4* xr = (f32x4*)(A.out + (size_t)(m0 + r) * DM) + lane;
#pragma unroll
            for (int j = 0; j < 4; ++j) xr[64 * j] = v[r][j] * rstd * gg[j]; } }
}

constexpr int NPHASES = 12;
#ifndef REPMASK
#define REPMASK 0
#endif
#define REPS(k) for (int rep_ = 0; rep_ < 1 + ((REPMASK >> (k)) & 1); ++rep_)
__global__ void __launch_bounds__(NTHREADS, 2) fwd_megakernel(Args args) {
    extern __shared__ __attribute__((aligned(16))) unsigned char lds[];
    cg::grid_group grid = cg::this_grid();
    const int G = gridDim.x, bx = blockIdx.x;
    unsigned char* ws = args.ws;
    PG8_LAS unsigned char* lds3 = (PG8_LAS unsigned char*)lds;
    const int lo = args.ph_lo, hi = args.ph_hi;
#define IN(k) (lo <= (k) && (k) < hi)
#define SEAM(k) do { if (IN(k) && IN((k) + 1)) xcd_barrier(bar); } while (0)
    if (lo < 0) grid.sync();
    volatile LAS unsigned* MISC = (volatile LAS unsigned*)(lds3 + LDS_BYTES - 64);
    if (threadIdx.x < 16) MISC[threadIdx.x] = 0u;
    __syncthreads();
    XcdBarrier bar = xcd_barrier_post((unsigned*)(ws + WS_BAR), MISC);
    if (IN(0)) REPS(0) { p0_prologue(args, lds, G); }
    SEAM(0);
    if (IN(1)) REPS(1) {
        {   pg8::Gemm g{(const bf16_t*)(ws + WS_H0), (const bf16_t*)(ws + WS_WIN), MT, NIN, DM}; pg8::StaticOrder S; S.init(MT, NIN, G, bx);
            pg8::EpiInProj E{(bf16_t*)(ws + WS_QQ), (bf16_t*)(ws + WS_KK), (bf16_t*)(ws + WS_VV), (bf16_t*)(ws + WS_GG), (float*)(ws + WS_LF), (float*)(ws + WS_UU), args.in[9]};
            pg8::gemm_phase<pg8::EpiInProj, pg8::StaticOrder, true, true>(lds3, g, S, E); }
        {   pg8::Gemm g{(const bf16_t*)(ws + WS_MEMH), (const bf16_t*)(ws + WS_WKV), MEMR, 2 * DM, DM}; pg8::StaticOrder S; S.init(MEMR, 2 * DM, G, (bx + G - (650 % G)) % G);
            pg8::EpiMemKV E{args.out + O_MK, args.out + O_MV, (bf16_t*)(ws + WS_KB)};
            pg8::gemm_phase<pg8::EpiMemKV, pg8::StaticOrder, true, true>(lds3, g, S, E); }
        {   pg8::Gemm g{(const bf16_t*)(ws + WS_WKV) + (size_t)DM * DM, (const bf16_t*)(ws + WS_MEMH), DM, MEMR, DM}; pg8::StaticOrder S; S.init(DM, MEMR, G, (bx + 2 * G - ((650 + 64) % G)) % G);
            pg8::EpiBf16Scale E{(bf16_t*)(ws + WS_VT), MEMR, nullptr, 1.0f};
            pg8::gemm_phase<pg8::EpiBf16Scale, pg8::StaticOrder, true, true>(lds3, g, S, E); }
    }
    SEAM(1);
    if (IN(2)) REPS(2) {
        REPS(14) for (int u = bx; u < 512; u += G) hgrn_sample_unit(args, lds, u);
        REPS(15) for (int u = bx; u < 1024; u += G) hgrn_local_unit(args, lds, u);
    }
    SEAM(2);
    if (IN(3)) REPS(3) { hgrn_scan(args, G); pool_states(args, G); }
    SEAM(3);
    if (IN(4)) REPS(4) {
        REPS(12) for (int u = bx; u < 1024; u += G) hgrn_out_unit(args, lds, u);
        REPS(13) for (int u = bx; u < 32 + 1024; u += G) { if (u < 32) pool_sample_unit(args, lds, u); else pool_unit(args, lds, u - 32); }
    }
    SEAM(4);
    if (IN(5)) {
        pg8::Gemm g{(const bf16_t*)(ws + WS_MIX), (const bf16_t*)(ws + WS_WOUT), NPR, DM, DM}; pg8::StaticOrder S; S.init(NPR, DM, G, bx);
        pg8::EpiResid E{args.in[0], args.in[1], NPR, (float*)(ws + WS_X1), NPR, (bf16_t*)(ws + WS_H0), (float*)(ws + WS_SS1)};
        pg8::gemm_phase<pg8::EpiResid, pg8::StaticOrder, true, true>(lds3, g, S, E);
        for (int u = bx; u < 256; u += G) sample_gemm<0>(lds, (const bf16_t*)(ws + WS_MIX) + (size_t)NPR * DM, DM, (const bf16_t*)(ws + WS_WOUT), DM, u, args.in[1], (float*)(ws + WS_X1) + (size_t)NPR * DM, (bf16_t*)(ws + WS_H0) + (size_t)NPR * DM, (float*)(ws + WS_SS1) + NPR, 1.0f);
    }
    SEAM(5);
    if (IN(6)) REPS(6) {
        pg8::Gemm g{(const bf16_t*)(ws + WS_H0), (const bf16_t*)(ws + WS_WCQ), NPR, DM, DM}; pg8::StaticOrder S; S.init(NPR, DM, G, bx);
        pg8::EpiBf16Scale E{(bf16_t*)(ws + WS_Q), DM, (const float*)(ws + WS_SS1), 0.0625f * 1.4426950408889634f};
        pg8::gemm_phase<pg8::EpiBf16Scale, pg8::StaticOrder, true, true>(lds3, g, S, E);
        for (int u = bx; u < 256; u += G) sample_gemm<1>(lds, (const bf16_t*)(ws + WS_H0) + (size_t)NPR * DM, DM, (const bf16_t*)(ws + WS_WCQ), DM, u, nullptr, nullptr, (bf16_t*)(ws + WS_Q) + (size_t)NPR * DM, (float*)(ws + WS_SS1) + NPR, 0.0625f * 1.4426950408889634f);
    }
    SEAM(6);
    if (IN(7)) REPS(7) {
        for (int u = bx; u < 1024; u += G) { if (u < 512) attn_sample_unit(args, lds, u); else attn_prompt_unit(args, lds, u - 512); }
    }
    SEAM(7);
    if (IN(8)) {
        const float* X1 = (const float*)(ws + WS_X1);
        pg8::Gemm g{(const bf16_t*)(ws + WS_O), (const bf16_t*)(ws + WS_WCO), NPR, DM, DM}; pg8::StaticOrder S; S.init(NPR, DM, G, bx);
        pg8::EpiResid E{X1, X1 + (size_t)NPR * DM, NPR, (float*)(ws + WS_SL), NPR, (bf16_t*)(ws + WS_MIX), (float*)(ws + WS_SS2)};
        pg8::gemm_phase<pg8::EpiResid, pg8::StaticOrder, true, true>(lds3, g, S, E);
        for (int u = bx; u < 256; u += G) sample_gemm<0>(lds, (const bf16_t*)(ws + WS_O) + (size_t)NPR * DM, DM, (const bf16_t*)(ws + WS_WCO), DM, u, X1 + (size_t)NPR * DM, (float*)(ws + WS_SL) + (size_t)NPR * DM, (bf16_t*)(ws + WS_MIX) + (size_t)NPR * DM, (float*)(ws + WS_SS2) + NPR, 1.0f);
    }
    SEAM(8);
    if (IN(9)) REPS(9) {
        pg8::Gemm g{(const bf16_t*)(ws + WS_MIX), (const bf16_t*)(ws + WS_WFFI), MT, NFF2, DM}; pg8::StaticOrder S; S.init(MT, NFF2, G, bx);
        pg8::EpiSwiGLU E{(bf16_t*)(ws + WS_A), (const float*)(ws + WS_SS2)};
        pg8::gemm_phase<pg8::EpiSwiGLU, pg8::StaticOrder, true, true>(lds3, g, S, E);
    }
    SEAM(9);
    if (IN(10)) {
        const float* X2 = (const float*)(ws + WS_SL);
        pg8::Gemm g{(const bf16_t*)(ws + WS_A), (const bf16_t*)(ws + WS_WFFO), NPR, DM, DFF}; pg8::StaticOrder S; S.init(NPR, DM, G, bx);
        pg8::EpiResid E{X2, X2 + (size_t)NPR * DM, NPR, args.out, NPR, nullptr, (float*)(ws + WS_SS3)};
        pg8::gemm_phase<pg8::EpiResid, pg8::StaticOrder, true, true>(lds3, g, S, E);
        for (int u = bx; u < 256; u += G) sample_gemm<0>(lds, (const bf16_t*)(ws + WS_A) + (size_t)NPR * DFF, DFF, (const bf16_t*)(ws + WS_WFFO), DFF, u, X2 + (size_t)NPR * DM, args.out + O_YS, nullptr, (float*)(ws + WS_SS3) + NPR, 1.0f);
    }
    SEAM(10);
#ifdef EXTRA_SYNCS
    for (int i_ = 0; i_ < EXTRA_SYNCS; ++i_) xcd_barrier(bar);
#endif
    if (IN(11)) { final_norm(args, G); }
#undef IN
#undef SEAM
}

#ifndef MK_MULTI
#define MK_MULTI 0
#endif
extern "C" void kernel_launch(void* const* d_in, const int* in_sizes, int n_in, void* d_out, int out_size, void* d_ws, size_t ws_size, hipStream_t stream) {
    static int grid = 0;
    if (grid == 0) {
        if (n_in != 23 || ws_size < WS_END) { fprintf(stderr, "kernel_launch: unexpected n_in %d / ws_size %zu\n", n_in, ws_size); grid = -1; return; }
        int dev = 0, cus = 0, per_cu = 0;
        hipGetDevice(&dev); hipDeviceGetAttribute(&cus, hipDeviceAttributeMultiprocessorCount, dev);
        if (hipFuncSetAttribute((const void*)fwd_megakernel, hipFuncAttributeMaxDynamicSharedMemorySize, LDS_BYTES) != hipSuccess) { fprintf(stderr, "kernel_launch: hipFuncSetAttribute failed\n"); grid = -1; return; }
        hipOccupancyMaxActiveBlocksPerMultiprocessor(&per_cu, (const void*)fwd_megakernel, NTHREADS, LDS_BYTES);
        (void)hipGetLastError();
        if (per_cu < 1) { fprintf(stderr, "kernel_launch: occupancy query says %d blocks/CU\n", per_cu); per_cu = 1; }
        grid = cus;
    }
    if (grid < 0) return;
    Args a{};
    for (int i = 0; i < 23; ++i) a.in[i] = (const float*)d_in[i];
    a.out = (float*)d_out; a.ws = (unsigned char*)d_ws;
#if MK_MULTI
    for (int p = 0; p < NPHASES; ++p) { a.ph_lo = p; a.ph_hi = p + 1; hipLaunchKernelGGL(fwd_megakernel, dim3(grid), dim3(NTHREADS), LDS_BYTES, stream, a); }
#else
    a.ph_lo = 0; a.ph_hi = NPHASES;
    if (hipMemsetAsync((char*)d_ws + WS_BAR, 0, BAR_BYTES, stream) != hipSuccess) { fprintf(stderr, "kernel_launch: memset failed\n"); return; }
    void* kargs[] = {&a};
    hipError_t e = hipLaunchCooperativeKernel((const void*)fwd_megakernel, dim3(grid), dim3(NTHREADS), kargs, LDS_BYTES, stream);
    if (e != hipSuccess) fprintf(stderr, "kernel_launch: cooperative launch failed: %s (grid %d)\n", hipGetErrorString(e), grid);
#endif
}
```

Measured before the change: 984.2 us.

## Store HGRN intermediates in fp16 and take residual bases from bf16 copies

Intermediate buffers (log-forget LF, pool input UU, per-chunk HGRN local states) are now stored as fp16 instead of fp32. The fp32 residual streams X1 and X2 are no longer written; the residual epilogues read the bf16 normalized-input copies (H0, MIX) as their base instead. Cross-attention V rows are also prefetched into registers before the softmax barrier, and REPS wrappers are added to more phases. This cuts workspace traffic across several memory-bound phases. In exchange the residual path and the recurrence inputs lose precision, which risks accuracy drift.

Result: faster. 923.2 us (-6.2%).

```diff
diff --git a/kernel.hip b/kernel.hip
--- a/kernel.hip
+++ b/kernel.hip
@@ -35,10 +35,14 @@
 typedef unsigned u32x2 __attribute__((ext_vector_type(2)));
 __device__ __forceinline__ float sigm(float z) { return 1.0f / (1.0f + __expf(-z)); }
 constexpr float RMS_EPS = 1e-6f;
+typedef _Float16 h2_t __attribute__((ext_vector_type(2)));
+__device__ __forceinline__ unsigned pk_h2(float a, float b) { h2_t v; v.x = (_Float16)a; v.y = (_Float16)b; return __builtin_bit_cast(unsigned, v); }
+__device__ __forceinline__ float h_lo(unsigned u) { return (float)__builtin_bit_cast(h2_t, u).x; }
+__device__ __forceinline__ float h_hi(unsigned u) { return (float)__builtin_bit_cast(h2_t, u).y; }
 
 struct EpiInProj {
     static constexpr bool PERM = true, AFTER_DRAIN = false;
-    bf16_t *QQ, *KK, *VV, *GG; float *LF, *UU; const float* lbraw;
+    bf16_t *QQ, *KK, *VV, *GG; unsigned short *LF, *UU; const float* lbraw;
     __device__ __forceinline__ void operator()(const f32x4 (&acc)[2][2][4][2], const Unit& u, int wr, int wc, int fr, int fq) const {
         const int seg = u.pn >> 1, colt = (u.pn & 1) * 256;
         const int row0 = u.pm * BM + wr * 64 + fr;
@@ -70,7 +74,7 @@
 #pragma unroll
                         for (int j = 0; j < 8; ++j) { const float e = __expf(-z[j]); const float sg = 1.0f / (1.0f + e); const float sgn = e / (1.0f + e);
                             lf[j] = __logf(lb[j] + (1.0f - lb[j]) * sg); kk[j] = (1.0f - lb[j]) * sgn; }
-                        *(f32x4*)(LF + off) = (f32x4){lf[0], lf[1], lf[2], lf[3]}; *(f32x4*)(LF + off + 4) = (f32x4){lf[4], lf[5], lf[6], lf[7]};
+                        { u32x4 w; w.x = pk_h2(lf[0], lf[1]); w.y = pk_h2(lf[2], lf[3]); w.z = pk_h2(lf[4], lf[5]); w.w = pk_h2(lf[6], lf[7]); *(u32x4*)(LF + off) = w; }
                         u32x4 w; w.x = cvt_pk_bf16(kk[0], kk[1]); w.y = cvt_pk_bf16(kk[2], kk[3]); w.z = cvt_pk_bf16(kk[4], kk[5]); w.w = cvt_pk_bf16(kk[6], kk[7]);
                         *(u32x4*)(KK + off) = w;
                     } else if (seg == 2) {
@@ -82,7 +86,7 @@
                         u32x4 w; w.x = cvt_pk_bf16(z[0], z[1]); w.y = cvt_pk_bf16(z[2], z[3]); w.z = cvt_pk_bf16(z[4], z[5]); w.w = cvt_pk_bf16(z[6], z[7]);
                         *(u32x4*)(GG + off) = w;
                     } else {
-                        *(f32x4*)(UU + off) = v0; *(f32x4*)(UU + off + 4) = v1;
+                        u32x4 w; w.x = pk_h2(z[0], z[1]); w.y = pk_h2(z[2], z[3]); w.z = pk_h2(z[4], z[5]); w.w = pk_h2(z[6], z[7]); *(u32x4*)(UU + off) = w;
                     }
                 }
         }
@@ -138,31 +142,44 @@
 
 struct EpiResid {
     static constexpr bool PERM = true, AFTER_DRAIN = false;
-    const float* baseP; const float* baseS; int base_rows;
-    float* out; int out_rows;
-    bf16_t* outb; float* ss;
+    const float* baseF;
+    const bf16_t* baseB;
+    float* out;
+    bf16_t* outb;
+    float* ss;
     __device__ __forceinline__ void operator()(const f32x4 (&acc)[2][2][4][2], const Unit& u, int wr, int wc, int fr, int fq) const {
         const int row0 = u.pm * BM + wr * 64 + fr;
 #pragma unroll
         for (int ai = 0; ai < 2; ++ai) {
             f32x4 pre[4][2][2];
-#pragma unroll
-            for (int m = 0; m < 4; ++m) { const int row = row0 + ai * HALF + m * 16;
-                const float* bp = row < 16384 ? baseP + (size_t)row * 1024 : baseS + (size_t)(row - 16384) * 1024; const bool bok = row < base_rows;
-#pragma unroll
-                for (int bj = 0; bj < 2; ++bj) { const int col = u.pn * BM + bj * HALF + wc * 32 + 8 * fq;
-                    pre[m][bj][0] = (f32x4){0.f, 0.f, 0.f, 0.f}; pre[m][bj][1] = pre[m][bj][0];
-                    if (bok) { pre[m][bj][0] = *(const f32x4*)(bp + col); pre[m][bj][1] = *(const f32x4*)(bp + col + 4); } } }
+            if (baseF) {
+#pragma unroll
+                for (int m = 0; m < 4; ++m) { const float* bp = baseF + (size_t)(row0 + ai * HALF + m * 16) * 1024;
+#pragma unroll
+                    for (int bj = 0; bj < 2; ++bj) { const int col = u.pn * BM + bj * HALF + wc * 32 + 8 * fq; pre[m][bj][0] = *(const f32x4*)(bp + col); pre[m][bj][1] = *(const f32x4*)(bp + col + 4); } }
+            } else {
+                u32x4 pb[4][2];
+#pragma unroll
+                for (int m = 0; m < 4; ++m) { const bf16_t* bp = baseB + (size_t)(row0 + ai * HALF + m * 16) * 1024;
+#pragma unroll
+                    for (int bj = 0; bj < 2; ++bj) pb[m][bj] = *(const u32x4*)(bp + u.pn * BM + bj * HALF + wc * 32 + 8 * fq); }
+#pragma unroll
+                for (int m = 0; m < 4; ++m)
+#pragma unroll
+                    for (int bj = 0; bj < 2; ++bj) { const u32x4 p = pb[m][bj];
+                        pre[m][bj][0] = (f32x4){__uint_as_float(p.x << 16), __uint_as_float(p.x & 0xffff0000u), __uint_as_float(p.y << 16), __uint_as_float(p.y & 0xffff0000u)};
+                        pre[m][bj][1] = (f32x4){__uint_as_float(p.z << 16), __uint_as_float(p.z & 0xffff0000u), __uint_as_float(p.w << 16), __uint_as_float(p.w & 0xffff0000u)}; }
+            }
 #pragma unroll
             for (int m = 0; m < 4; ++m) {
-                const int row = row0 + ai * HALF + m * 16; const bool ook = row < out_rows;
+                const int row = row0 + ai * HALF + m * 16;
                 float s = 0.f;
 #pragma unroll
                 for (int bj = 0; bj < 2; ++bj) {
                     const int col = u.pn * BM + bj * HALF + wc * 32 + 8 * fq;
                     const f32x4 v0 = acc[ai][bj][m][0] + pre[m][bj][0], v1 = acc[ai][bj][m][1] + pre[m][bj][1];
                     s += (v0[0] * v0[0] + v0[1] * v0[1]) + (v0[2] * v0[2] + v0[3] * v0[3]) + (v1[0] * v1[0] + v1[1] * v1[1]) + (v1[2] * v1[2] + v1[3] * v1[3]);
-                    if (ook) { *(f32x4*)(out + (size_t)row * 1024 + col) = v0; *(f32x4*)(out + (size_t)row * 1024 + col + 4) = v1; }
+                    if (out) { *(f32x4*)(out + (size_t)row * 1024 + col) = v0; *(f32x4*)(out + (size_t)row * 1024 + col + 4) = v1; }
                     if (outb) { u32x4 w; w.x = cvt_pk_bf16(v0[0], v0[1]); w.y = cvt_pk_bf16(v0[2], v0[3]); w.z = cvt_pk_bf16(v1[0], v1[1]); w.w = cvt_pk_bf16(v1[2], v1[3]); *(u32x4*)(outb + (size_t)row * 1024 + col) = w; }
                 }
                 s += __shfl_xor(s, 16); s += __shfl_xor(s, 32);
@@ -390,7 +407,7 @@
     __syncthreads();
 }
 
-using pg8::bf16_t; using pg8::f32x4; using pg8::u32x4; using pg8::bf16x8;
+using pg8::bf16_t; using pg8::f32x4; using pg8::u32x4; using pg8::bf16x8; using pg8::pk_h2; using pg8::h_lo; using pg8::h_hi;
 typedef unsigned u32x2v __attribute__((ext_vector_type(2)));
 constexpr int DM = 1024, NPR = 16384, NSM = 128, MT = 16640, NVALID = 16512, SEQ = 2048;
 constexpr int HW = 512, NIN = 2560, DFF = 2816, NFF2 = 5632, MEMR = 2048;
@@ -401,7 +418,7 @@
 constexpr size_t O_YP = 0, O_YS = 16777216, O_HP = 16908288, O_PP = 17432576, O_MK = 17494016, O_MV = 19591168, O_HS = 21688320, O_PS = 30076928;
 
 constexpr size_t MiB = 1u << 20;
-constexpr size_t WS_SS1 = 0, WS_SS2 = 128 * 1024, WS_SS3 = 256 * 1024, WS_BAR = 512 * 1024, BAR_BYTES = 16384;
+constexpr size_t WS_SS1 = 0, WS_SS2 = 128 * 1024, WS_SS3 = 256 * 1024, WS_BAR = 512 * 1024, BAR_BYTES = 16384, WS_SSD = 384 * 1024;
 constexpr size_t WS_WIN = 1 * MiB, WS_WOUT = 6 * MiB, WS_WCQ = 8 * MiB, WS_WCO = 10 * MiB, WS_WFFI = 12 * MiB, WS_WFFO = 23 * MiB, WS_WKV = 29 * MiB, WS_PMIX = 33 * MiB;
 constexpr size_t WS_MEMH = 34 * MiB, WS_KB = 38 * MiB, WS_VT = 42 * MiB, WS_DEC = 46 * MiB;
 constexpr size_t WS_H0 = 47 * MiB;
@@ -509,14 +526,14 @@
 constexpr int BS = 129;
 constexpr int L_BC = 0, L_TOT = 33024, L_QM = 35072, L_KM = 52480, L_VT = 69888, L_SP = 88320, L_AL = 123136, L_PART = 132352, L_EM = 132864;
 constexpr size_t WS_SPT = WS_X1;
-__device__ __forceinline__ void hgrn_lf_load(f32x4 (&lf)[4], const float* LF, int R0, int C0, int t) {
-#pragma unroll
-    for (int i = 0; i < 4; ++i) { const int idx = i * 512 + t, s = idx >> 5, k4 = idx & 31; lf[i] = *(const f32x4*)(LF + (size_t)(R0 + s) * HW + C0 + k4 * 4); }
-}
-__device__ __forceinline__ void hgrn_cumsum(const f32x4 (&lf)[4], float* Bc, float* tot, int t) {
-#pragma unroll
-    for (int i = 0; i < 4; ++i) { const int idx = i * 512 + t, s = idx >> 5, k4 = idx & 31; const f32x4 v = lf[i];
-        float* d = Bc + s * BS + k4 * 4; d[0] = v[0]; d[1] = v[1]; d[2] = v[2]; d[3] = v[3]; }
+__device__ __forceinline__ void hgrn_lf_load(u32x2v (&lf)[4], const unsigned short* LF, int R0, int C0, int t) {
+#pragma unroll
+    for (int i = 0; i < 4; ++i) { const int idx = i * 512 + t, s = idx >> 5, k4 = idx & 31; lf[i] = *(const u32x2v*)(LF + (size_t)(R0 + s) * HW + C0 + k4 * 4); }
+}
+__device__ __forceinline__ void hgrn_cumsum(const u32x2v (&lf)[4], float* Bc, float* tot, int t) {
+#pragma unroll
+    for (int i = 0; i < 4; ++i) { const int idx = i * 512 + t, s = idx >> 5, k4 = idx & 31; const u32x2v v = lf[i];
+        float* d = Bc + s * BS + k4 * 4; d[0] = h_lo(v.x); d[1] = h_hi(v.x); d[2] = h_lo(v.y); d[3] = h_hi(v.y); }
     __syncthreads();
     const int seg = t >> 7, k = t & 127; float run = 0.f;
 #pragma unroll
@@ -537,8 +554,8 @@
     float* Bc = (float*)(lds + L_BC); float* tot = (float*)(lds + L_TOT);
     bf16_t* kdT = (bf16_t*)(lds + L_QM); bf16_t* vT = (bf16_t*)(lds + L_VT);
     const bf16_t* KK = (const bf16_t*)(ws + WS_KK); const bf16_t* VV = (const bf16_t*)(ws + WS_VV);
-    f32x4 lf[4]; u32x4 kkr[2], vvr[2];
-    hgrn_lf_load(lf, (const float*)(ws + WS_LF), R0, C0, t);
+    u32x2v lf[4]; u32x4 kkr[2], vvr[2];
+    hgrn_lf_load(lf, (const unsigned short*)(ws + WS_LF), R0, C0, t);
 #pragma unroll
     for (int i = 0; i < 2; ++i) { const int k0 = (w + 8 * i) * 8; kkr[i] = *(const u32x4*)(KK + (size_t)(R0 + l) * HW + C0 + k0); vvr[i] = *(const u32x4*)(VV + (size_t)(R0 + l) * HW + C0 + k0); }
     hgrn_cumsum(lf, Bc, tot, t);
@@ -556,9 +573,9 @@
     for (int ks = 0; ks < 2; ++ks) { const bf16x8 a = *(const bf16x8*)(kdT + (16 * w + lr) * 72 + ks * 32 + lq * 8);
 #pragma unroll
         for (int vt = 0; vt < 8; ++vt) { const bf16x8 bb = *(const bf16x8*)(vT + (16 * vt + lr) * 72 + ks * 32 + lq * 8); acc[vt] = MFMA16(a, bb, acc[vt]); } }
-    float* SLT = (float*)(ws + WS_SL) + (size_t)unit * 16384;
-#pragma unroll
-    for (int vt = 0; vt < 8; ++vt) *(f32x4*)(SLT + (16 * vt + lr) * 128 + 16 * w + lq * 4) = acc[vt];
+    unsigned short* SLT = (unsigned short*)(ws + WS_SL) + (size_t)unit * 16384;
+#pragma unroll
+    for (int vt = 0; vt < 8; ++vt) { u32x2v o; o.x = pk_h2(acc[vt][0], acc[vt][1]); o.y = pk_h2(acc[vt][2], acc[vt][3]); *(u32x2v*)(SLT + (16 * vt + lr) * 128 + 16 * w + lq * 4) = o; }
     if (t < 128) ((float*)(ws + WS_DEC))[unit * 128 + t] = __expf(Bc[63 * BS + t]);
     __syncthreads();
 }
@@ -569,8 +586,8 @@
     float* Bc = (float*)(lds + L_BC); float* tot = (float*)(lds + L_TOT); float* part = (float*)(lds + L_PART); float* em = (float*)(lds + L_EM);
     bf16_t* qm = (bf16_t*)(lds + L_QM); bf16_t* km = (bf16_t*)(lds + L_KM); bf16_t* vT = (bf16_t*)(lds + L_VT); bf16_t* spT = (bf16_t*)(lds + L_SP); bf16_t* aL = (bf16_t*)(lds + L_AL);
     const bf16_t* QQ = (const bf16_t*)(ws + WS_QQ); const bf16_t* KK = (const bf16_t*)(ws + WS_KK); const bf16_t* VV = (const bf16_t*)(ws + WS_VV);
-    f32x4 lf[4]; u32x4 qqr[2], kkr[2], vvr[2], spr[4], ggr[2];
-    hgrn_lf_load(lf, (const float*)(ws + WS_LF), R0, C0, t);
+    u32x2v lf[4]; u32x4 qqr[2], kkr[2], vvr[2], spr[4], ggr[2];
+    hgrn_lf_load(lf, (const unsigned short*)(ws + WS_LF), R0, C0, t);
 #pragma unroll
     for (int i = 0; i < 2; ++i) { const int idx = (i * 512 + t) * 8, s = idx >> 7, k0 = idx & 127; const size_t go = (size_t)(R0 + s) * HW + C0 + k0; qqr[i] = *(const u32x4*)(QQ + go); kkr[i] = *(const u32x4*)(KK + go);
         vvr[i] = *(const u32x4*)(VV + (size_t)(R0 + l) * HW + C0 + (w + 8 * i) * 8); }
@@ -643,24 +660,24 @@
     __syncthreads();
 }
 __device__ __forceinline__ void hgrn_scan(const Args& A, int G) {
-    const f32x4* SLT = (const f32x4*)(A.ws + WS_SL); const f32x4* DEC4 = (const f32x4*)(A.ws + WS_DEC); u32x2v* SPT = (u32x2v*)(A.ws + WS_SPT); float* outp = A.out + O_HP;
+    const u32x2v* SLT = (const u32x2v*)(A.ws + WS_SL); const f32x4* DEC4 = (const f32x4*)(A.ws + WS_DEC); u32x2v* SPT = (u32x2v*)(A.ws + WS_SPT); float* outp = A.out + O_HP;
     for (int e = blockIdx.x * NTHREADS + threadIdx.x; e < 32 * 4096; e += G * NTHREADS) { const int bh = e >> 12, i4 = e & 4095, v = i4 >> 5, k4 = i4 & 31;
         f32x4 S = (f32x4){0.f, 0.f, 0.f, 0.f};
-        const f32x4* p = SLT + (size_t)bh * 32 * 4096 + i4; u32x2v* q = SPT + (size_t)bh * 32 * 4096 + i4; const f32x4* dp = DEC4 + (size_t)bh * 32 * 32 + k4;
-#pragma unroll
-        for (int hf = 0; hf < 2; ++hf) { f32x4 loc[16], dd[16];
+        const u32x2v* p = SLT + (size_t)bh * 32 * 4096 + i4; u32x2v* q = SPT + (size_t)bh * 32 * 4096 + i4; const f32x4* dp = DEC4 + (size_t)bh * 32 * 32 + k4;
+#pragma unroll
+        for (int hf = 0; hf < 2; ++hf) { u32x2v loc[16]; f32x4 dd[16];
 #pragma unroll
             for (int c = 0; c < 16; ++c) { loc[c] = p[(size_t)(hf * 16 + c) * 4096]; dd[c] = dp[(hf * 16 + c) * 32]; }
 #pragma unroll
-            for (int c = 0; c < 16; ++c) { u32x2v o; o.x = pk2(S[0], S[1]); o.y = pk2(S[2], S[3]); q[(size_t)(hf * 16 + c) * 4096] = o; S = S * dd[c] + loc[c]; } }
+            for (int c = 0; c < 16; ++c) { u32x2v o; o.x = pk2(S[0], S[1]); o.y = pk2(S[2], S[3]); q[(size_t)(hf * 16 + c) * 4096] = o; const f32x4 lv = (f32x4){h_lo(loc[c].x), h_hi(loc[c].x), h_lo(loc[c].y), h_hi(loc[c].y)}; S = S * dd[c] + lv; } }
         float* ob = outp + (size_t)bh * 16384 + (k4 * 4) * 128 + v; ob[0] = S[0]; ob[128] = S[1]; ob[256] = S[2]; ob[384] = S[3]; }
 }
 __device__ __forceinline__ void pool_states(const Args& A, int G) {
-    const float* UU = (const float*)(A.ws + WS_UU);
+    const _Float16* UU = (const _Float16*)(A.ws + WS_UU);
     const int gt = blockIdx.x * NTHREADS + threadIdx.x, NGT = G * NTHREADS;
-    for (int i = gt; i < 8 * 15 * 512; i += NGT) { const int cch = i & 511, j = (i >> 9) % 15, b = i / (15 * 512); A.out[O_PP + i] = UU[(size_t)(b * SEQ + 2033 + j) * HW + cch]; }
+    for (int i = gt; i < 8 * 15 * 512; i += NGT) { const int cch = i & 511, j = (i >> 9) % 15, b = i / (15 * 512); A.out[O_PP + i] = (float)UU[(size_t)(b * SEQ + 2033 + j) * HW + cch]; }
     for (int i = gt; i < 128 * 15 * 512; i += NGT) { const int cch = i & 511, j = (i >> 9) % 15, b = i / (15 * 512);
-        A.out[O_PS + i] = (j < 14) ? A.in[4][(size_t)(b * 15 + j + 1) * 512 + cch] : UU[(size_t)(NPR + b) * HW + cch]; }
+        A.out[O_PS + i] = (j < 14) ? A.in[4][(size_t)(b * 15 + j + 1) * 512 + cch] : (float)UU[(size_t)(NPR + b) * HW + cch]; }
 }
 __device__ __forceinline__ void hgrn_sample_unit(const Args& A, unsigned char* lds, int unit) {
     const int t = threadIdx.x, b = unit >> 2, h = unit & 3, row = NPR + b, C0 = h * 128;
@@ -672,7 +689,7 @@
 #pragma unroll
     for (int i = 0; i < 8; ++i) sreg[i] = *(const f32x4*)(S0 + ((t >> 5) * 8 + i) * 128 + (t & 31) * 4);
     if (t < 128) { const size_t go = (size_t)row * HW + C0 + t;
-        qs[t] = bf2f(((const bf16_t*)(ws + WS_QQ))[go]); ks[t] = bf2f(((const bf16_t*)(ws + WS_KK))[go]); fs[t] = __expf(((const float*)(ws + WS_LF))[go]); vs[t] = bf2f(((const bf16_t*)(ws + WS_VV))[go]); }
+        qs[t] = bf2f(((const bf16_t*)(ws + WS_QQ))[go]); ks[t] = bf2f(((const bf16_t*)(ws + WS_KK))[go]); fs[t] = __expf((float)__builtin_bit_cast(_Float16, ((const unsigned short*)(ws + WS_LF))[go])); vs[t] = bf2f(((const bf16_t*)(ws + WS_VV))[go]); }
     __syncthreads();
     const int v4 = t & 31, kg = t >> 5;
     const f32x4 vv = *(const f32x4*)(vs + v4 * 4);
@@ -698,8 +715,8 @@
     const int tt = unit >> 2, g = unit & 3, win = 2 << g;
     unsigned char* ws = A.ws;
     float* ext = (float*)(lds + LP_EXT); bf16_t* pl = (bf16_t*)(lds + LP_PL); bf16_t* mx = (bf16_t*)(lds + LP_MX);
-    const float* UU = (const float*)(ws + WS_UU);
-    u32x4 mreg[4]; f32x4 ereg[5];
+    const unsigned short* UU = (const unsigned short*)(ws + WS_UU);
+    u32x4 mreg[4]; u32x2v ereg[5];
     {
         const bf16_t* PM = (const bf16_t*)(ws + WS_PMIX) + (size_t)g * 16384;
 #pragma unroll
@@ -707,7 +724,7 @@
         { const int b = tt >> 5, t0 = (tt & 31) * 64;
 #pragma unroll
             for (int i5 = 0; i5 < 5; ++i5) { const int idx = i5 * 512 + t, i = idx >> 5, c4 = idx & 31; const int tp = t0 - 15 + i;
-                ereg[i5] = (f32x4){0.f, 0.f, 0.f, 0.f}; if (idx < 79 * 32 && tp >= 0) ereg[i5] = *(const f32x4*)(UU + (size_t)(b * SEQ + tp) * HW + g * 128 + c4 * 4); } }
+                ereg[i5] = (u32x2v){0u, 0u}; if (idx < 79 * 32 && tp >= 0) ereg[i5] = *(const u32x2v*)(UU + (size_t)(b * SEQ + tp) * HW + g * 128 + c4 * 4); } }
 #pragma unroll
         for (int i = 0; i < 4; ++i) { const int idx = i * 512 + t, d = idx >> 4, c8 = idx & 15; *(u32x4*)(mx + d * 136 + c8 * 8) = mreg[i]; }
     }
@@ -715,7 +732,7 @@
     {
         const int b = tt >> 5, t0 = (tt & 31) * 64; rowbase = b * SEQ + t0;
 #pragma unroll
-        for (int i5 = 0; i5 < 5; ++i5) { const int idx = i5 * 512 + t, i = idx >> 5, c4 = idx & 31; if (idx < 79 * 32) *(f32x4*)(ext + i * 128 + c4 * 4) = ereg[i5]; }
+        for (int i5 = 0; i5 < 5; ++i5) { const int idx = i5 * 512 + t, i = idx >> 5, c4 = idx & 31; if (idx < 79 * 32) *(f32x4*)(ext + i * 128 + c4 * 4) = (f32x4){h_lo(ereg[i5].x), h_hi(ereg[i5].x), h_lo(ereg[i5].y), h_hi(ereg[i5].y)}; }
         __syncthreads();
         const int cch = t & 127, tg = t >> 7;
 #pragma unroll 4
@@ -753,7 +770,7 @@
     const int su = unit >> 2, g = unit & 3, win = 2 << g;
     unsigned char* ws = A.ws;
     bf16_t* pl = (bf16_t*)(lds + LP_PL); bf16_t* mx = (bf16_t*)(lds + LP_MX);
-    const float* UU = (const float*)(ws + WS_UU);
+    const _Float16* UU = (const _Float16*)(ws + WS_UU);
     const bf16_t* PM = (const bf16_t*)(ws + WS_PMIX) + (size_t)g * 16384;
     u32x4 mreg[4];
 #pragma unroll
@@ -761,7 +778,7 @@
     const int cch = t & 127, sq = t >> 7;
     const float psc_w = A.in[12][g * 128 + 16 * w + lr];
 #pragma unroll
-    for (int i = 0; i < 4; ++i) { const int tok = sq * 4 + i, sb = su * 16 + tok; const float uv = UU[(size_t)(NPR + sb) * HW + g * 128 + cch];
+    for (int i = 0; i < 4; ++i) { const int tok = sq * 4 + i, sb = su * 16 + tok; const float uv = (float)UU[(size_t)(NPR + sb) * HW + g * 128 + cch];
         float pv[15];
 #pragma unroll
         for (int j = 0; j < 15; ++j) pv[j] = A.in[4][(size_t)(sb * 15 + j) * 512 + g * 128 + cch];
@@ -791,21 +808,22 @@
     bf16_t* Pw = (bf16_t*)(lds + 73728) + w * (16 * 264);
     const bf16_t* kg = KB + (size_t)(b * 256) * DM + h * 256;
     const bf16_t* vg = VT + (size_t)(h * 256) * MEMR + b * 256;
-    u32x4 stg[4];
-#define AT_LOADK(c) _Pragma("unroll") for (int i_ = 0; i_ < 4; ++i_) { const int idx_ = i_ * 512 + t; stg[i_] = *(const u32x4*)(kg + (size_t)((c) * 64 + (idx_ >> 5)) * DM + (idx_ & 31) * 8); }
-#define AT_LOADV(c) _Pragma("unroll") for (int i_ = 0; i_ < 4; ++i_) { const int idx_ = i_ * 512 + t; stg[i_] = *(const u32x4*)(vg + (size_t)(idx_ >> 3) * MEMR + (c) * 64 + (idx_ & 7) * 8); }
-#define AT_STOREK(bf) _Pragma("unroll") for (int i_ = 0; i_ < 4; ++i_) { const int idx_ = i_ * 512 + t; *(u32x4*)(CB + (bf) * 18432 + (idx_ >> 5) * 264 + (idx_ & 31) * 8) = stg[i_]; }
-#define AT_STOREV(bf) _Pragma("unroll") for (int i_ = 0; i_ < 4; ++i_) { const int idx_ = i_ * 512 + t; *(u32x4*)(CB + (bf) * 18432 + (idx_ >> 3) * 72 + (idx_ & 7) * 8) = stg[i_]; }
-    AT_LOADK(0);
+    u32x4 stg0[4], stg1[4];
+#define AT_LOADK(c, STG) _Pragma("unroll") for (int i_ = 0; i_ < 4; ++i_) { const int idx_ = i_ * 512 + t; STG[i_] = *(const u32x4*)(kg + (size_t)((c) * 64 + (idx_ >> 5)) * DM + (idx_ & 31) * 8); }
+#define AT_LOADV(c, STG) _Pragma("unroll") for (int i_ = 0; i_ < 4; ++i_) { const int idx_ = i_ * 512 + t; STG[i_] = *(const u32x4*)(vg + (size_t)(idx_ >> 3) * MEMR + (c) * 64 + (idx_ & 7) * 8); }
+#define AT_STOREK(bf, STG) _Pragma("unroll") for (int i_ = 0; i_ < 4; ++i_) { const int idx_ = i_ * 512 + t; *(u32x4*)(CB + (bf) * 18432 + (idx_ >> 5) * 264 + (idx_ & 31) * 8) = STG[i_]; }
+#define AT_STOREV(bf, STG) _Pragma("unroll") for (int i_ = 0; i_ < 4; ++i_) { const int idx_ = i_ * 512 + t; *(u32x4*)(CB + (bf) * 18432 + (idx_ >> 3) * 72 + (idx_ & 7) * 8) = STG[i_]; }
+    AT_LOADK(0, stg0); AT_LOADK(1, stg1);
     bf16x8 qa[8];
 #pragma unroll
     for (int ks = 0; ks < 8; ++ks) qa[ks] = *(const bf16x8*)(Q + (size_t)(R0 + lr) * DM + h * 256 + ks * 32 + lq * 8);
-    AT_STOREK(0);
+    AT_STOREK(0, stg0);
     __syncthreads();
     f32x4 sacc[16]; f32x4 oacc[16]; bf16x8 pa[8]; float rinv[4];
 #pragma unroll
     for (int st = 0; st < 8; ++st) {
-        if (st + 1 < 4) { AT_LOADK(st + 1); } else if (st + 1 < 8) { AT_LOADV(st - 3); }
+        if (st & 1) { if (st + 2 < 4) { AT_LOADK(st + 2, stg1); } else if (st + 2 < 8) { AT_LOADV(st - 2, stg1); } }
+        else        { if (st + 2 < 4) { AT_LOADK(st + 2, stg0); } else if (st + 2 < 8) { AT_LOADV(st - 2, stg0); } }
         const bf16_t* cb = CB + (st & 1) * 18432;
         if (st < 4) {
 #pragma unroll
@@ -837,7 +855,8 @@
 #pragma unroll
                 for (int k2 = 0; k2 < 2; ++k2) { const bf16x8 bb = *(const bf16x8*)(cb + (dt * 16 + lr) * 72 + k2 * 32 + lq * 8); oacc[dt] = MFMA16(pa[c * 2 + k2], bb, oacc[dt]); if (k2 == 1 && (dt & 1)) __builtin_amdgcn_sched_barrier(0); }
         }
-        if (st + 1 < 4) { AT_STOREK((st + 1) & 1); } else if (st + 1 < 8) { AT_STOREV((st + 1) & 1); }
+        if (st & 1) { if (st + 1 < 4) { AT_STOREK(0, stg0); } else if (st + 1 < 8) { AT_STOREV(0, stg0); } }
+        else        { if (st + 1 < 4) { AT_STOREK(1, stg1); } else if (st + 1 < 8) { AT_STOREV(1, stg1); } }
         __syncthreads();
     }
 #pragma unroll
@@ -858,23 +877,31 @@
     const int b = unit >> 2, h = unit & 3;
     unsigned char* ws = A.ws;
     float* qs = (float*)lds; float* sc = qs + 256; float* red = sc + 256; float* po = red + 16;
+    const float* Kc = A.in[5] + (size_t)b * 256 * 1024 + h * 256; const float* Vc = A.in[6] + (size_t)b * 256 * 1024 + h * 256;
+    const int rl = l >> 4, c16 = l & 15;
+    f32x4 kr[8][4];
+#pragma unroll
+    for (int p = 0; p < 8; ++p)
+#pragma unroll
+        for (int i = 0; i < 4; ++i) kr[p][i] = *(const f32x4*)(Kc + (size_t)(p * 32 + w * 4 + rl) * 1024 + i * 64 + c16 * 4);
     if (t < 256) qs[t] = bf2f(((const bf16_t*)(ws + WS_Q))[(size_t)(NPR + b) * DM + h * 256 + t]);
     __syncthreads();
-    const float* Kc = A.in[5] + (size_t)b * 256 * 1024 + h * 256; const float* Vc = A.in[6] + (size_t)b * 256 * 1024 + h * 256;
     {
-        const int rl = l >> 4, c16 = l & 15;
         f32x4 q4[4];
 #pragma unroll
         for (int i = 0; i < 4; ++i) q4[i] = *(const f32x4*)(qs + i * 64 + c16 * 4);
-#pragma unroll 4
-        for (int p = 0; p < 8; ++p) { const int m = p * 32 + w * 4 + rl; const float* kr = Kc + (size_t)m * 1024; float s = 0.f;
-#pragma unroll
-            for (int i = 0; i < 4; ++i) { const f32x4 kv = *(const f32x4*)(kr + i * 64 + c16 * 4); s += (kv[0] * q4[i][0] + kv[1] * q4[i][1]) + (kv[2] * q4[i][2] + kv[3] * q4[i][3]); }
+#pragma unroll
+        for (int p = 0; p < 8; ++p) { const int m = p * 32 + w * 4 + rl; float s = 0.f;
+#pragma unroll
+            for (int i = 0; i < 4; ++i) { const f32x4 kv = kr[p][i]; s += (kv[0] * q4[i][0] + kv[1] * q4[i][1]) + (kv[2] * q4[i][2] + kv[3] * q4[i][3]); }
             s += __shfl_xor(s, 1); s += __shfl_xor(s, 2); s += __shfl_xor(s, 4); s += __shfl_xor(s, 8);
             if (c16 == 0) sc[m] = s; }
     }
-    __syncthreads();
-    if (t < 256) { float v = sc[t]; float mx = v;
+    f32x4 vr[32];
+#pragma unroll
+    for (int i = 0; i < 32; ++i) vr[i] = *(const f32x4*)(Vc + (size_t)(w * 32 + i) * 1024 + l * 4);
+    __syncthreads();
+    if (t < 256) { float mx = sc[t];
 #pragma unroll
         for (int o = 1; o < 64; o <<= 1) mx = fmaxf(mx, __shfl_xor(mx, o));
         if (l == 0) red[w] = mx; }
@@ -888,8 +915,8 @@
     __syncthreads();
     {
         f32x4 o = (f32x4){0.f, 0.f, 0.f, 0.f};
-#pragma unroll 8
-        for (int i = 0; i < 32; ++i) { const int m = w * 32 + i; const f32x4 vv = *(const f32x4*)(Vc + (size_t)m * 1024 + l * 4); o += vv * sc[m]; }
+#pragma unroll
+        for (int i = 0; i < 32; ++i) o += vr[i] * sc[w * 32 + i];
         *(f32x4*)(po + w * 256 + l * 4) = o;
     }
     __syncthreads();
@@ -901,7 +928,7 @@
 }
 
 template <int KIND>
-__device__ __forceinline__ void sample_gemm(unsigned char* lds, const bf16_t* Asm, int lda, const bf16_t* Bt, int K, int unit, const float* base, float* out, bf16_t* outb, float* ss, float scale) {
+__device__ __forceinline__ void sample_gemm(unsigned char* lds, const bf16_t* Asm, int lda, const bf16_t* Bt, int K, int unit, const float* base, const bf16_t* baseb, float* out, bf16_t* outb, float* ss, float scale) {
     const int t = threadIdx.x, w = t >> 6, l = t & 63, lr = l & 15, lq = l >> 4;
     const int rb = unit & 3, cb = unit >> 2, kw = K >> 3, k0 = w * kw, nks = kw >> 5;
     f32x4 acc[2]; acc[0] = (f32x4){0.f, 0.f, 0.f, 0.f}; acc[1] = acc[0];
@@ -920,7 +947,7 @@
     float v = 0.f;
 #pragma unroll
     for (int i = 0; i < 8; ++i) v += red[(i * 32 + row) * 16 + col];
-    if (KIND == 0) { const float val = base[(size_t)grow * DM + gcol] + v; out[(size_t)grow * DM + gcol] = val; if (outb) outb[(size_t)grow * DM + gcol] = (bf16_t)f2bf(val);
+    if (KIND == 0) { const float val = (base ? base[(size_t)grow * DM + gcol] : bf2f(baseb[(size_t)grow * DM + gcol])) + v; if (out) out[(size_t)grow * DM + gcol] = val; if (outb) outb[(size_t)grow * DM + gcol] = (bf16_t)f2bf(val);
         float sq = val * val; sq += __shfl_xor(sq, 1); sq += __shfl_xor(sq, 2); sq += __shfl_xor(sq, 4); sq += __shfl_xor(sq, 8);
         if (col == 0) atomicAdd(ss + grow, sq);
     } else { const float rstd = __builtin_amdgcn_rsqf(ss[grow] * (1.0f / DM) + EPS); outb[(size_t)grow * DM + gcol] = (bf16_t)f2bf(v * rstd * scale); }
@@ -968,7 +995,7 @@
     SEAM(0);
     if (IN(1)) REPS(1) {
         {   pg8::Gemm g{(const bf16_t*)(ws + WS_H0), (const bf16_t*)(ws + WS_WIN), MT, NIN, DM}; pg8::StaticOrder S; S.init(MT, NIN, G, bx);
-            pg8::EpiInProj E{(bf16_t*)(ws + WS_QQ), (bf16_t*)(ws + WS_KK), (bf16_t*)(ws + WS_VV), (bf16_t*)(ws + WS_GG), (float*)(ws + WS_LF), (float*)(ws + WS_UU), args.in[9]};
+            pg8::EpiInProj E{(bf16_t*)(ws + WS_QQ), (bf16_t*)(ws + WS_KK), (bf16_t*)(ws + WS_VV), (bf16_t*)(ws + WS_GG), (unsigned short*)(ws + WS_LF), (unsigned short*)(ws + WS_UU), args.in[9]};
             pg8::gemm_phase<pg8::EpiInProj, pg8::StaticOrder, true, true>(lds3, g, S, E); }
         {   pg8::Gemm g{(const bf16_t*)(ws + WS_MEMH), (const bf16_t*)(ws + WS_WKV), MEMR, 2 * DM, DM}; pg8::StaticOrder S; S.init(MEMR, 2 * DM, G, (bx + G - (650 % G)) % G);
             pg8::EpiMemKV E{args.out + O_MK, args.out + O_MV, (bf16_t*)(ws + WS_KB)};
@@ -990,30 +1017,30 @@
         REPS(13) for (int u = bx; u < 32 + 1024; u += G) { if (u < 32) pool_sample_unit(args, lds, u); else pool_unit(args, lds, u - 32); }
     }
     SEAM(4);
-    if (IN(5)) {
+    if (IN(5)) REPS(5) {
         pg8::Gemm g{(const bf16_t*)(ws + WS_MIX), (const bf16_t*)(ws + WS_WOUT), NPR, DM, DM}; pg8::StaticOrder S; S.init(NPR, DM, G, bx);
-        pg8::EpiResid E{args.in[0], args.in[1], NPR, (float*)(ws + WS_X1), NPR, (bf16_t*)(ws + WS_H0), (float*)(ws + WS_SS1)};
+        pg8::EpiResid E{args.in[0], nullptr, nullptr, (bf16_t*)(ws + WS_H0), (float*)(ws + (rep_ ? WS_SSD : WS_SS1))};
         pg8::gemm_phase<pg8::EpiResid, pg8::StaticOrder, true, true>(lds3, g, S, E);
-        for (int u = bx; u < 256; u += G) sample_gemm<0>(lds, (const bf16_t*)(ws + WS_MIX) + (size_t)NPR * DM, DM, (const bf16_t*)(ws + WS_WOUT), DM, u, args.in[1], (float*)(ws + WS_X1) + (size_t)NPR * DM, (bf16_t*)(ws + WS_H0) + (size_t)NPR * DM, (float*)(ws + WS_SS1) + NPR, 1.0f);
+        for (int u = bx; u < 256; u += G) sample_gemm<0>(lds, (const bf16_t*)(ws + WS_MIX) + (size_t)NPR * DM, DM, (const bf16_t*)(ws + WS_WOUT), DM, u, args.in[1], nullptr, nullptr, (bf16_t*)(ws + WS_H0) + (size_t)NPR * DM, (float*)(ws + (rep_ ? WS_SSD : WS_SS1)) + NPR, 1.0f);
     }
     SEAM(5);
     if (IN(6)) REPS(6) {
         pg8::Gemm g{(const bf16_t*)(ws + WS_H0), (const bf16_t*)(ws + WS_WCQ), NPR, DM, DM}; pg8::StaticOrder S; S.init(NPR, DM, G, bx);
         pg8::EpiBf16Scale E{(bf16_t*)(ws + WS_Q), DM, (const float*)(ws + WS_SS1), 0.0625f * 1.4426950408889634f};
         pg8::gemm_phase<pg8::EpiBf16Scale, pg8::StaticOrder, true, true>(lds3, g, S, E);
-        for (int u = bx; u < 256; u += G) sample_gemm<1>(lds, (const bf16_t*)(ws + WS_H0) + (size_t)NPR * DM, DM, (const bf16_t*)(ws + WS_WCQ), DM, u, nullptr, nullptr, (bf16_t*)(ws + WS_Q) + (size_t)NPR * DM, (float*)(ws + WS_SS1) + NPR, 0.0625f * 1.4426950408889634f);
+        for (int u = bx; u < 256; u += G) sample_gemm<1>(lds, (const bf16_t*)(ws + WS_H0) + (size_t)NPR * DM, DM, (const bf16_t*)(ws + WS_WCQ), DM, u, nullptr, nullptr, nullptr, (bf16_t*)(ws + WS_Q) + (size_t)NPR * DM, (float*)(ws + WS_SS1) + NPR, 0.0625f * 1.4426950408889634f);
     }
     SEAM(6);
     if (IN(7)) REPS(7) {
-        for (int u = bx; u < 1024; u += G) { if (u < 512) attn_sample_unit(args, lds, u); else attn_prompt_unit(args, lds, u - 512); }
+        REPS(16) for (int u = bx; u < 512; u += G) attn_sample_unit(args, lds, u);
+        REPS(17) for (int u = bx; u < 512; u += G) attn_prompt_unit(args, lds, u);
     }
     SEAM(7);
-    if (IN(8)) {
-        const float* X1 = (const float*)(ws + WS_X1);
+    if (IN(8)) REPS(8) {
         pg8::Gemm g{(const bf16_t*)(ws + WS_O), (const bf16_t*)(ws + WS_WCO), NPR, DM, DM}; pg8::StaticOrder S; S.init(NPR, DM, G, bx);
-        pg8::EpiResid E{X1, X1 + (size_t)NPR * DM, NPR, (float*)(ws + WS_SL), NPR, (bf16_t*)(ws + WS_MIX), (float*)(ws + WS_SS2)};
+        pg8::EpiResid E{nullptr, (const bf16_t*)(ws + WS_H0), nullptr, (bf16_t*)(ws + WS_MIX), (float*)(ws + (rep_ ? WS_SSD : WS_SS2))};
         pg8::gemm_phase<pg8::EpiResid, pg8::StaticOrder, true, true>(lds3, g, S, E);
-        for (int u = bx; u < 256; u += G) sample_gemm<0>(lds, (const bf16_t*)(ws + WS_O) + (size_t)NPR * DM, DM, (const bf16_t*)(ws + WS_WCO), DM, u, X1 + (size_t)NPR * DM, (float*)(ws + WS_SL) + (size_t)NPR * DM, (bf16_t*)(ws + WS_MIX) + (size_t)NPR * DM, (float*)(ws + WS_SS2) + NPR, 1.0f);
+        for (int u = bx; u < 256; u += G) sample_gemm<0>(lds, (const bf16_t*)(ws + WS_O) + (size_t)NPR * DM, DM, (const bf16_t*)(ws + WS_WCO), DM, u, nullptr, (const bf16_t*)(ws + WS_H0) + (size_t)NPR * DM, nullptr, (bf16_t*)(ws + WS_MIX) + (size_t)NPR * DM, (float*)(ws + (rep_ ? WS_SSD : WS_SS2)) + NPR, 1.0f);
     }
     SEAM(8);
     if (IN(9)) REPS(9) {
@@ -1022,12 +1049,11 @@
         pg8::gemm_phase<pg8::EpiSwiGLU, pg8::StaticOrder, true, true>(lds3, g, S, E);
     }
     SEAM(9);
-    if (IN(10)) {
-        const float* X2 = (const float*)(ws + WS_SL);
+    if (IN(10)) REPS(10) {
         pg8::Gemm g{(const bf16_t*)(ws + WS_A), (const bf16_t*)(ws + WS_WFFO), NPR, DM, DFF}; pg8::StaticOrder S; S.init(NPR, DM, G, bx);
-        pg8::EpiResid E{X2, X2 + (size_t)NPR * DM, NPR, args.out, NPR, nullptr, (float*)(ws + WS_SS3)};
+        pg8::EpiResid E{nullptr, (const bf16_t*)(ws + WS_MIX), args.out, nullptr, (float*)(ws + (rep_ ? WS_SSD : WS_SS3))};
         pg8::gemm_phase<pg8::EpiResid, pg8::StaticOrder, true, true>(lds3, g, S, E);
-        for (int u = bx; u < 256; u += G) sample_gemm<0>(lds, (const bf16_t*)(ws + WS_A) + (size_t)NPR * DFF, DFF, (const bf16_t*)(ws + WS_WFFO), DFF, u, X2 + (size_t)NPR * DM, args.out + O_YS, nullptr, (float*)(ws + WS_SS3) + NPR, 1.0f);
+        for (int u = bx; u < 256; u += G) sample_gemm<0>(lds, (const bf16_t*)(ws + WS_A) + (size_t)NPR * DFF, DFF, (const bf16_t*)(ws + WS_WFFO), DFF, u, nullptr, (const bf16_t*)(ws + WS_MIX) + (size_t)NPR * DM, args.out + O_YS, nullptr, (float*)(ws + (rep_ ? WS_SSD : WS_SS3)) + NPR, 1.0f);
     }
     SEAM(10);
 #ifdef EXTRA_SYNCS
```
